# Optimization experiments

Measured on AMD Instinct MI355X. Metric: run time of the kernel, lower is better.

Reference implementation:

```python
"""One trunk layer (DEPTH layers) of a hybrid diffusion / flow-matching backbone, run for two request groups with shared weights.

Per layer (adaLN-modulated, pre-RMSNorm, plain residual adds):
  x += 1/2 * gate1 * SwiGLU_1(mod(RMSNorm(x)))            (macaron half-step FFN)
  x += gate2 * Mixer(mod(RMSNorm(x)))                     (parallel gated branches)
  x += 1/2 * gate3 * SwiGLU_2(mod(RMSNorm(x)))            (macaron half-step FFN)
Mixer: one combined input projection, columns split into
  Fourier branch (4 channel groups x 128): Re(2-D DFT over (positions, group channels)), linear map -> D_MODEL
  GLA branch (4 heads, dk=128, dv=256): bidirectional chunked gated linear attention with a low-rank
      data-dependent decay (separate decay parameters per direction), per-head RMSNorm, SiLU output gate,
      linear map -> D_MODEL
  branch gates: per-channel sigmoid gate per branch, weighted sum, one output projection.
Context tokens are modulated by c_ctx and read only context; latent GLA scans start from the
context's final scan state of the same direction; the Fourier branch treats context and latent as
separate sequences. Latent tokens get a fixed 2-D sin-cos grid position embedding at trunk entry.

Inputs:
  x_prompt      (BATCH, SEQ, D_MODEL)         context tokens of new requests
  x_sample      (DEC_BATCH, DEC_SEQ, D_MODEL) noisy latent tokens (grid rows = DEC_SEQ // GRID_W)
  state_gla_fwd (DEC_BATCH, DEPTH, N_HEADS, DK_HEAD, DV_HEAD) cached final forward context GLA state
  state_gla_bwd (DEC_BATCH, DEPTH, N_HEADS, DK_HEAD, DV_HEAD) cached final backward context GLA state
  c             (DEC_BATCH, D_MODEL)          conditioning vectors
  c_ctx         (D_MODEL,)                    learned context conditioning vector
  ... weights (leading DEPTH dim where per-layer)
Output tuple:
  (y_prompt      (BATCH, SEQ, D_MODEL),
   y_sample      (DEC_BATCH, DEC_SEQ, D_MODEL),
   new_state_fwd (BATCH, DEPTH, N_HEADS, DK_HEAD, DV_HEAD),
   new_state_bwd (BATCH, DEPTH, N_HEADS, DK_HEAD, DV_HEAD))
"""
import jax, jax.numpy as jnp
from jax import lax

D_MODEL = 1024
BATCH = 16
SEQ = 256
DEPTH = 1
DEC_BATCH = 4
DEC_SEQ = 4096

GRID_W = 64
N_FOURIER_GROUPS = 4
FOURIER_GROUP_W = 128
D_FOURIER = N_FOURIER_GROUPS * FOURIER_GROUP_W
N_HEADS = 4
DK_HEAD = 128
DV_HEAD = 256
DK_TOT = N_HEADS * DK_HEAD
DV_TOT = N_HEADS * DV_HEAD
GATE_RANK = 16
GATE_TEMP = 16.0
CHUNK = 32
D_FF = 2816
N_MOD = 9
RMS_EPS = 1e-6
POS_BASE = 10000.0
IN_COLS = D_FOURIER + 2 * DK_TOT + 2 * DV_TOT + 2 * GATE_RANK + 2 * D_MODEL


def rms_norm(x, gain):
    x32 = x.astype(jnp.float32)
    y = x32 * lax.rsqrt(jnp.mean(x32 * x32, axis=-1, keepdims=True) + RMS_EPS)
    return (y * gain.astype(jnp.float32)).astype(x.dtype)


def modulate(h, shift, scale):
    return h * (1.0 + scale) + shift


def swiglu(h, w_gate, w_up, w_down):
    return (jax.nn.silu(h @ w_gate) * (h @ w_up)) @ w_down


def grid_pos_embed(n_tokens, dtype):
    rows = n_tokens // GRID_W
    row = jnp.repeat(jnp.arange(rows, dtype=jnp.float32), GRID_W)
    col = jnp.tile(jnp.arange(GRID_W, dtype=jnp.float32), rows)
    n_freq = D_MODEL // 4
    omega = POS_BASE ** (-jnp.arange(n_freq, dtype=jnp.float32) / n_freq)
    ra = row[:, None] * omega
    ca = col[:, None] * omega
    return jnp.concatenate([jnp.sin(ra), jnp.cos(ra), jnp.sin(ca), jnp.cos(ca)], axis=-1).astype(dtype)


def fourier_mix(f):
    B, T, _ = f.shape
    g = f.astype(jnp.float32).reshape(B, T, N_FOURIER_GROUPS, FOURIER_GROUP_W).transpose(0, 2, 1, 3)
    m = jnp.fft.fft2(g, norm="ortho").real
    return m.transpose(0, 2, 1, 3).reshape(B, T, D_FOURIER)


def _to_chunks(x):
    B, T, H, d = x.shape
    return x.reshape(B, T // CHUNK, CHUNK, H, d).transpose(1, 0, 3, 2, 4)


def gla_chunked(q, k, v, log_a, s0):
    """Gated linear attention S_t = diag(a_t) S_{t-1} + k_t^T v_t, o_t = q_t S_t, evaluated chunkwise.
    q, k, log_a: (B, T, H, DK_HEAD); v: (B, T, H, DV_HEAD); s0: (B, H, DK_HEAD, DV_HEAD).
    Returns o (B, T, H, DV_HEAD) and final state (B, H, DK_HEAD, DV_HEAD), float32."""
    B, T = q.shape[0], q.shape[1]
    mask = jnp.tril(jnp.ones((CHUNK, CHUNK), dtype=bool))[:, :, None]

    def step(S, inp):
        qc, kc, vc, ac = inp
        b = jnp.cumsum(ac, axis=2)
        o_inter = jnp.einsum('bhid,bhdv->bhiv', qc * jnp.exp(b), S)
        diff = b[:, :, :, None, :] - b[:, :, None, :, :]
        decay = jnp.where(mask, jnp.exp(jnp.minimum(diff, 0.0)), 0.0)
        scores = jnp.einsum('bhid,bhjd,bhijd->bhij', qc, kc, decay)
        o_intra = jnp.einsum('bhij,bhjv->bhiv', scores, vc)
        b_last = b[:, :, -1, :]
        S_new = jnp.exp(b_last)[..., None] * S + jnp.einsum(
            'bhjd,bhjv->bhdv', kc * jnp.exp(b_last[:, :, None, :] - b), vc)
        return S_new, o_inter + o_intra

    s_final, o = lax.scan(step, s0.astype(jnp.float32),
                          (_to_chunks(q), _to_chunks(k), _to_chunks(v), _to_chunks(log_a)))
    o = o.transpose(1, 0, 3, 2, 4).reshape(B, T, N_HEADS, DV_HEAD)
    return o, s_final


def mixer(h, s_fwd, s_bwd, w_in, w_alpha_fwd, b_alpha_fwd, w_alpha_bwd, b_alpha_bwd,
          gla_norm, w_proj_fourier, w_proj_gla, w_out):
    B, T, _ = h.shape
    z = h @ w_in
    cuts = [D_FOURIER, D_FOURIER + DK_TOT, D_FOURIER + 2 * DK_TOT, D_FOURIER + 2 * DK_TOT + DV_TOT,
            D_FOURIER + 2 * DK_TOT + 2 * DV_TOT, D_FOURIER + 2 * DK_TOT + 2 * DV_TOT + 2 * GATE_RANK]
    f, q, k, v, r, a_lr, g = jnp.split(z, cuts, axis=-1)

    branch_a = fourier_mix(f).astype(h.dtype) @ w_proj_fourier

    qh = q.astype(jnp.float32).reshape(B, T, N_HEADS, DK_HEAD) * (DK_HEAD ** -0.5)
    kh = k.astype(jnp.float32).reshape(B, T, N_HEADS, DK_HEAD)
    vh = v.astype(jnp.float32).reshape(B, T, N_HEADS, DV_HEAD)
    a32 = a_lr.astype(jnp.float32)
    la_f = jax.nn.log_sigmoid(a32[..., :GATE_RANK] @ w_alpha_fwd.astype(jnp.float32)
                              + b_alpha_fwd.astype(jnp.float32)) / GATE_TEMP
    la_b = jax.nn.log_sigmoid(a32[..., GATE_RANK:] @ w_alpha_bwd.astype(jnp.float32)
                              + b_alpha_bwd.astype(jnp.float32)) / GATE_TEMP
    la_f = la_f.reshape(B, T, N_HEADS, DK_HEAD)
    la_b = la_b.reshape(B, T, N_HEADS, DK_HEAD)
    o_f, sf = gla_chunked(qh, kh, vh, la_f, s_fwd)
    o_b, sb = gla_chunked(jnp.flip(qh, 1), jnp.flip(kh, 1), jnp.flip(vh, 1), jnp.flip(la_b, 1), s_bwd)
    o = o_f + jnp.flip(o_b, 1)
    o = o * lax.rsqrt(jnp.mean(o * o, axis=-1, keepdims=True) + RMS_EPS)
    o = o.reshape(B, T, DV_TOT) * gla_norm.astype(jnp.float32)
    o = (o * jax.nn.silu(r.astype(jnp.float32))).astype(h.dtype)
    branch_b = o @ w_proj_gla

    g_a, g_b = jnp.split(jax.nn.sigmoid(g), 2, axis=-1)
    y = (g_a * branch_a + g_b * branch_b) @ w_out
    return y, sf, sb


def trunk_layer(x, mod, s_fwd, s_bwd, norm_ffn1, w_ffn1_gate, w_ffn1_up, w_ffn1_down,
                norm_mix, w_in, w_alpha_fwd, b_alpha_fwd, w_alpha_bwd, b_alpha_bwd, gla_norm,
                w_proj_fourier, w_proj_gla, w_out, norm_ffn2, w_ffn2_gate, w_ffn2_up, w_ffn2_down):
    sh1, sc1, gt1, sh2, sc2, gt2, sh3, sc3, gt3 = jnp.split(mod, N_MOD, axis=-1)
    h = modulate(rms_norm(x, norm_ffn1), sh1, sc1)
    x = x + (0.5 * gt1 * swiglu(h, w_ffn1_gate, w_ffn1_up, w_ffn1_down)).astype(x.dtype)
    h = modulate(rms_norm(x, norm_mix), sh2, sc2).astype(x.dtype)
    y, sf, sb = mixer(h, s_fwd, s_bwd, w_in, w_alpha_fwd, b_alpha_fwd, w_alpha_bwd, b_alpha_bwd,
                      gla_norm, w_proj_fourier, w_proj_gla, w_out)
    x = x + (gt2 * y).astype(x.dtype)
    h = modulate(rms_norm(x, norm_ffn2), sh3, sc3)
    x = x + (0.5 * gt3 * swiglu(h, w_ffn2_gate, w_ffn2_up, w_ffn2_down)).astype(x.dtype)
    return x, sf, sb


def setup_inputs(seed: int = 0) -> dict:
    key = jax.random.key(seed)
    ks = jax.random.split(key, 32)
    L, D = DEPTH, D_MODEL

    def nrm(k, shape, scale):
        return jax.random.normal(k, shape, jnp.float32) * scale

    def gain(k, shape):
        return 1.0 + 0.02 * jax.random.normal(k, shape, jnp.float32)

    st_shape = (DEC_BATCH, L, N_HEADS, DK_HEAD, DV_HEAD)
    return {
        "x_prompt": nrm(ks[0], (BATCH, SEQ, D), 1.0),
        "x_sample": nrm(ks[1], (DEC_BATCH, DEC_SEQ, D), 1.0),
        "state_gla_fwd": nrm(ks[2], st_shape, 1.0),
        "state_gla_bwd": nrm(ks[3], st_shape, 1.0),
        "c": nrm(ks[4], (DEC_BATCH, D), 1.0),
        "c_ctx": nrm(ks[5], (D,), 1.0),
        "w_ada": nrm(ks[6], (L, D, N_MOD * D), D ** -0.5),
        "b_ada": nrm(ks[7], (L, N_MOD * D), 0.02),
        "norm_ffn1": gain(ks[8], (L, D)),
        "w_ffn1_gate": nrm(ks[9], (L, D, D_FF), D ** -0.5),
        "w_ffn1_up": nrm(ks[10], (L, D, D_FF), D ** -0.5),
        "w_ffn1_down": nrm(ks[11], (L, D_FF, D), D_FF ** -0.5),
        "norm_mix": gain(ks[12], (L, D)),
        "w_in": nrm(ks[13], (L, D, IN_COLS), D ** -0.5),
        "w_alpha_fwd": nrm(ks[14], (L, GATE_RANK, DK_TOT), GATE_RANK ** -0.5),
        "b_alpha_fwd": nrm(ks[15], (L, DK_TOT), 0.1),
        "w_alpha_bwd": nrm(ks[16], (L, GATE_RANK, DK_TOT), GATE_RANK ** -0.5),
        "b_alpha_bwd": nrm(ks[17], (L, DK_TOT), 0.1),
        "gla_norm": gain(ks[18], (L, DV_TOT)),
        "w_proj_fourier": nrm(ks[19], (L, D_FOURIER, D), D_FOURIER ** -0.5),
        "w_proj_gla": nrm(ks[20], (L, DV_TOT, D), DV_TOT ** -0.5),
        "w_out": nrm(ks[21], (L, D, D), D ** -0.5),
        "norm_ffn2": gain(ks[22], (L, D)),
        "w_ffn2_gate": nrm(ks[23], (L, D, D_FF), D ** -0.5),
        "w_ffn2_up": nrm(ks[24], (L, D, D_FF), D ** -0.5),
        "w_ffn2_down": nrm(ks[25], (L, D_FF, D), D_FF ** -0.5),
        "final_norm": gain(ks[26], (D,)),
    }


def reference(x_prompt, x_sample, state_gla_fwd, state_gla_bwd, c, c_ctx, w_ada, b_ada,
              norm_ffn1, w_ffn1_gate, w_ffn1_up, w_ffn1_down, norm_mix, w_in,
              w_alpha_fwd, b_alpha_fwd, w_alpha_bwd, b_alpha_bwd, gla_norm,
              w_proj_fourier, w_proj_gla, w_out, norm_ffn2, w_ffn2_gate, w_ffn2_up, w_ffn2_down,
              final_norm):
    xc = x_prompt
    xl = x_sample + grid_pos_embed(x_sample.shape[1], x_sample.dtype)
    zero_state = jnp.zeros((x_prompt.shape[0], N_HEADS, DK_HEAD, DV_HEAD), jnp.float32)
    new_fwd, new_bwd = [], []
    for l in range(DEPTH):
        prm = (norm_ffn1[l], w_ffn1_gate[l], w_ffn1_up[l], w_ffn1_down[l], norm_mix[l], w_in[l],
               w_alpha_fwd[l], b_alpha_fwd[l], w_alpha_bwd[l], b_alpha_bwd[l], gla_norm[l],
               w_proj_fourier[l], w_proj_gla[l], w_out[l], norm_ffn2[l], w_ffn2_gate[l],
               w_ffn2_up[l], w_ffn2_down[l])
        mod_ctx = (jax.nn.silu(c_ctx) @ w_ada[l] + b_ada[l])[None, None, :]
        mod_lat = (jax.nn.silu(c) @ w_ada[l] + b_ada[l])[:, None, :]
        xc, sf, sb = trunk_layer(xc, mod_ctx, zero_state, zero_state, *prm)
        new_fwd.append(sf)
        new_bwd.append(sb)
        xl, _, _ = trunk_layer(xl, mod_lat, state_gla_fwd[:, l], state_gla_bwd[:, l], *prm)
    y_prompt = rms_norm(xc, final_norm)
    y_sample = rms_norm(xl, final_norm)
    new_state_fwd = jnp.stack(new_fwd, axis=1)
    new_state_bwd = jnp.stack(new_bwd, axis=1)
    return (y_prompt, y_sample, new_state_fwd, new_state_bwd)
```

## Files before the change

### kernel.hip

```cpp
#include <hip/hip_runtime.h>
#include <hip/hip_cooperative_groups.h>
#include <cstdio>
namespace cg = cooperative_groups;

#ifndef MULTI_LAUNCH
#define MULTI_LAUNCH 0
#endif

#ifdef ONLY
#define PH_ON(n) ((n)==ONLY)
#else
#define PH_ON(n) 1
#endif
#define DI __device__ __forceinline__
#define LAS __attribute__((address_space(3)))
typedef unsigned short bf16_t;
typedef short bf16x8 __attribute__((ext_vector_type(8)));
typedef short s16x4 __attribute__((ext_vector_type(4)));
typedef float f32x2 __attribute__((ext_vector_type(2)));
typedef float f32x4 __attribute__((ext_vector_type(4)));
typedef float f32x16 __attribute__((ext_vector_type(16)));
typedef unsigned u32x2 __attribute__((ext_vector_type(2)));
typedef unsigned u32x4 __attribute__((ext_vector_type(4)));
typedef __bf16 bf2_t __attribute__((ext_vector_type(2)));

constexpr int MT = 20480, MCTX = 4096, DM = 1024, DFF = 2816;
constexpr size_t MiB = 1048576;
constexpr size_t OFF_WUP = 0, OFF_WDN = 11 * MiB, OFF_WINS = 16 * MiB + MiB / 2, OFF_WINN = 22 * MiB + MiB / 2, OFF_WPF = 29 * MiB, OFF_WPG = 30 * MiB,
                 OFF_WOUT = 32 * MiB, OFF_SMALL = 34 * MiB, POOL = 36 * MiB;
constexpr size_t OFF_MOD = OFF_SMALL, OFF_DBUF = OFF_SMALL + 256 * 1024, OFF_C256 = POOL + 144 * MiB, OFF_S256 = POOL + 146 * MiB;
constexpr size_t P_A = POOL, P_QKV = POOL + 40 * MiB, P_R = POOL + 120 * MiB, P_ALR = POOL + 160 * MiB, P_U = POOL + 163 * MiB, P_FM = POOL + 200 * MiB,
                 P_DFTC = POOL + 40 * MiB, P_DFTS = POOL + 72 * MiB, P_GT = POOL + 104 * MiB, P_ACT = POOL + 40 * MiB, P_ZG = POOL + 40 * MiB, P_PART = POOL + 40 * MiB;
constexpr size_t WS_NEED = 256 * MiB;
constexpr int LDS_BYTES = 131072 + 16;
constexpr size_t OFF_BAR = OFF_SMALL + MiB;
constexpr int NPHASE = 21;

struct Params { const float* in[27]; float* out; unsigned char* ws; int nseq; int seq[47]; };
typedef const __attribute__((address_space(4))) Params CParams;

DI unsigned opq(unsigned o) { asm volatile("" : "+v"(o)); return o; }
DI int TID() { return (int)opq(__builtin_amdgcn_workitem_id_x()); }
DI int BID() { unsigned b = __builtin_amdgcn_workgroup_id_x(); asm volatile("" : "+s"(b)); return (int)b; }
DI unsigned pk2(float a, float b) { f32x2 v = {a, b}; bf2_t r = __builtin_convertvector(v, bf2_t); return __builtin_bit_cast(unsigned, r); }
DI float bflo(unsigned u) { return __uint_as_float(u << 16); }
DI float bfhi(unsigned u) { return __uint_as_float(u & 0xffff0000u); }
DI float bf2f(bf16_t x) { return __uint_as_float(((unsigned)x) << 16); }
DI float siluf_(float x) { return x * __builtin_amdgcn_rcpf(1.f + __expf(-x)); }
DI int modv(int m) { return m < MCTX ? 4 : ((m - MCTX) >> 12); }

DI void tr_tile(LAS float* tl, const float* src, int ld, int k0, int c0, bf16_t* dst, int ldd, int r0, float scale) {
    const int tid = TID();
    { const int i = tid >> 4, j4 = tid & 15;
#pragma unroll
      for (int h = 0; h < 2; ++h) { const f32x4 v = *(const f32x4*)(src + (size_t)(k0 + i + 32 * h) * ld + c0 + 4 * j4); LAS float* d = tl + (i + 32 * h) * 65 + 4 * j4; d[0] = v[0]; d[1] = v[1]; d[2] = v[2]; d[3] = v[3]; } }
    __syncthreads();
    { const int n = tid >> 3, kk = tid & 7; LAS const float* s = tl + (8 * kk) * 65 + n;
      u32x4 o; o[0] = pk2(s[0] * scale, s[65] * scale); o[1] = pk2(s[130] * scale, s[195] * scale); o[2] = pk2(s[260] * scale, s[325] * scale); o[3] = pk2(s[390] * scale, s[455] * scale);
      *(u32x4*)(dst + (size_t)(r0 + n) * ldd + k0 + 8 * kk) = o; }
    __syncthreads();
}
DI void conv_ffn(LAS float* tl, CParams& p, int which, int first, int stride) {
    const float* wg = p.in[which ? 23 : 9]; const float* wu = p.in[which ? 24 : 10]; const float* wd = p.in[which ? 25 : 11];
    bf16_t* wup = (bf16_t*)(p.ws + OFF_WUP); bf16_t* wdn = (bf16_t*)(p.ws + OFF_WDN);
    for (int j = first; j < 1408 + 704; j += stride) {
        if (j < 1408) { const int q = j >> 4, kt = j & 15; const int pp = q >> 2, bj = (q >> 1) & 1, hf = q & 1;
            tr_tile(tl, bj ? wu : wg, DFF, 64 * kt, 128 * pp + 64 * hf, wup, 1024, 64 * q, 1.f); }
        else { const int jj = j - 1408; const int nb = jj / 44, kt = jj % 44; tr_tile(tl, wd, 1024, 64 * kt, 64 * nb, wdn, DFF, 64 * nb, 1.f); }
    }
}
DI void prep_phase(LAS unsigned char* lds, CParams& p) {
    LAS float* tl = (LAS float*)lds;
    const int tid = TID();
    { const float* c = p.in[4]; const float* cctx = p.in[5]; const float* wada = p.in[6]; float* part = (float*)(p.ws + P_PART);
      for (int job = BID(); job < 256; job += gridDim.x) {
          const int ks = job >> 3, cc = job & 7;
          __syncthreads();
          if (tid < 160) { const int v = tid >> 5, kk = tid & 31; const int k = ks * 32 + kk; const float x = (v < 4) ? c[v * 1024 + k] : cctx[k]; tl[tid] = siluf_(x); }
          __syncthreads();
          if (tid < 288) { const int col = cc * 1152 + 4 * tid; f32x4 a0 = {0, 0, 0, 0}, a1 = a0, a2 = a0, a3 = a0, a4 = a0;
#pragma unroll 8
              for (int kk = 0; kk < 32; ++kk) { const f32x4 w = *(const f32x4*)(wada + (size_t)(ks * 32 + kk) * 9216 + col);
                  a0 += tl[kk] * w; a1 += tl[32 + kk] * w; a2 += tl[64 + kk] * w; a3 += tl[96 + kk] * w; a4 += tl[128 + kk] * w; }
              float* o = part + (size_t)(ks * 5) * 9216 + col; *(f32x4*)o = a0; *(f32x4*)(o + 9216) = a1; *(f32x4*)(o + 2 * 9216) = a2; *(f32x4*)(o + 3 * 9216) = a3; *(f32x4*)(o + 4 * 9216) = a4; }
      }
      __syncthreads(); }
    conv_ffn(tl, p, 0, BID(), gridDim.x);
    { const float* win = p.in[13]; bf16_t* wins = (bf16_t*)(p.ws + OFF_WINS); bf16_t* winn = (bf16_t*)(p.ws + OFF_WINN);
      bf16_t* wpf = (bf16_t*)(p.ws + OFF_WPF); bf16_t* wpg = (bf16_t*)(p.ws + OFF_WPG); bf16_t* wout = (bf16_t*)(p.ws + OFF_WOUT);
      for (int j = BID(); j < 512 + 784 + 128 + 256 + 256; j += gridDim.x) {
          if (j < 512) { const int rb = j >> 4, kt = j & 15; tr_tile(tl, win, 5664, 64 * kt, 512 + 64 * rb, wins, 1024, 1024 + 64 * rb, rb < 8 ? 0.08838834764831845f : 1.f); }
          else if (j < 1296) { const int jj = j - 512; const int rb = jj >> 4, kt = jj & 15; const int c0 = rb < 16 ? 2560 + 64 * rb : (rb < 48 ? 3616 + 64 * (rb - 16) : 3584);
              tr_tile(tl, win, 5664, 64 * kt, c0, winn, 1024, 64 * rb, 1.f); }
          else if (j < 1424) { const int jj = j - 1296; const int rb = jj >> 3, kt = jj & 7; tr_tile(tl, p.in[19], 1024, 64 * kt, 64 * rb, wpf, 1536, 64 * rb, 1.f); }
          else if (j < 1680) { const int jj = j - 1424; const int rb = jj >> 4, kt = jj & 15; tr_tile(tl, p.in[20], 1024, 64 * kt, 64 * rb, wpf + 512, 1536, 64 * rb, 1.f); }
          else { const int jj = j - 1680; const int rb = jj >> 4, kt = jj & 15; tr_tile(tl, p.in[21], 1024, 64 * kt, 64 * rb, wout, 1024, 64 * rb, 1.f); }
      }
      LAS float* wf = tl; LAS float* ct = tl + 64 * 129; LAS float* st = ct + 128;
      for (int j = BID(); j < 128; j += gridDim.x) {
          const int kt = j >> 3, g = (j >> 1) & 3, lh = j & 1;
          __syncthreads();
          if (tid < 128) { float s, c; sincospif((float)tid * (1.f / 64.f), &s, &c); ct[tid] = c; st[tid] = s; }
#pragma unroll
          for (int i = 0; i < 4; ++i) { const int e = tid + 512 * i; const int r = e >> 5, c4 = e & 31; const f32x4 v = *(const f32x4*)(win + (size_t)(64 * kt + r) * 5664 + g * 128 + 4 * c4);
              LAS float* d = wf + r * 129 + 4 * c4; d[0] = v[0]; d[1] = v[1]; d[2] = v[2]; d[3] = v[3]; }
          __syncthreads();
          const int w = tid >> 6, k = tid & 63; const int l0 = 64 * lh + 8 * w;
          float ac[8], as[8];
#pragma unroll
          for (int i = 0; i < 8; ++i) { ac[i] = 0.f; as[i] = 0.f; }
          for (int c = 0; c < 128; ++c) { const float x = wf[k * 129 + c];
#pragma unroll
              for (int i = 0; i < 8; ++i) { const int idx = (c * (l0 + i)) & 127; ac[i] += x * ct[idx]; as[i] += x * st[idx]; } }
#pragma unroll
          for (int i = 0; i < 8; ++i) { const int row = g * 128 + l0 + i; const unsigned a = pk2(ac[i], -as[i]);
              wins[(size_t)row * 1024 + 64 * kt + k] = (bf16_t)(a & 0xffffu); wins[(size_t)(512 + row) * 1024 + 64 * kt + k] = (bf16_t)(a >> 16); }
      }
    }
}
DI void modreduce_phase(CParams& p) {
    const float* part = (const float*)(p.ws + P_PART); const float* bada = p.in[7]; float* mod = (float*)(p.ws + OFF_MOD);
    for (int i = BID() * 512 + TID(); i < 5 * 9216; i += gridDim.x * 512) { const int v = i / 9216, col = i - v * 9216; float s = bada[col];
        for (int ks = 0; ks < 32; ++ks) s += part[(size_t)(ks * 5 + v) * 9216 + col];
        mod[i] = s; }
}
template <int MODE, int NR> DI void norm_rows(CParams& p, int m0, int stride, const f32x4 (&x)[NR][4], const f32x4 (&gain)[4], bf16_t* hbuf) {
    const int lane = TID() & 63;
    float ss[NR];
#pragma unroll
    for (int r = 0; r < NR; ++r) { ss[r] = 0.f;
#pragma unroll
        for (int i = 0; i < 4; ++i) ss[r] += x[r][i][0] * x[r][i][0] + x[r][i][1] * x[r][i][1] + x[r][i][2] * x[r][i][2] + x[r][i][3] * x[r][i][3]; }
#pragma unroll
    for (int o = 32; o >= 1; o >>= 1)
#pragma unroll
        for (int r = 0; r < NR; ++r) ss[r] += __shfl_xor(ss[r], o);
    if (MODE == 3) {
#pragma unroll
        for (int r = 0; r < NR; ++r) { const int m = m0 + r * stride; const float rinv = rsqrtf(ss[r] * (1.f / 1024.f) + 1e-6f); float* xo = p.out + (size_t)m * 1024;
#pragma unroll
            for (int i = 0; i < 4; ++i) *(f32x4*)(xo + 256 * i + 4 * lane) = x[r][i] * rinv * gain[i]; }
    } else {
        u32x2 hv[NR][4];
#pragma unroll
        for (int r = 0; r < NR; ++r) { const int m = m0 + r * stride; const float rinv = rsqrtf(ss[r] * (1.f / 1024.f) + 1e-6f);
            const float* md = (const float*)(p.ws + OFF_MOD) + modv(m) * 9216 + MODE * 3072;
#pragma unroll
            for (int i = 0; i < 4; ++i) { const int c = 256 * i + 4 * lane; const f32x4 sh = *(const f32x4*)(md + c), sc = *(const f32x4*)(md + 1024 + c);
                const f32x4 y = x[r][i] * rinv * gain[i] * (1.f + sc) + sh; hv[r][i][0] = pk2(y[0], y[1]); hv[r][i][1] = pk2(y[2], y[3]); } }
#pragma unroll
        for (int r = 0; r < NR; ++r) { const int m = m0 + r * stride;
#pragma unroll
            for (int i = 0; i < 4; ++i) { const int c = 256 * i + 4 * lane;
                if (MODE == 0) *(f32x4*)(p.out + (size_t)m * 1024 + c) = x[r][i];
                *(u32x2*)(hbuf + (size_t)m * 1024 + c) = hv[r][i]; } }
    }
}
template <int MODE> DI void norm_phase(CParams& p) {
    const int lane = TID() & 63; const int wg = BID() * 8 + (TID() >> 6), nw = gridDim.x * 8;
    const float* gsrc = p.in[MODE == 0 ? 8 : (MODE == 1 ? 12 : (MODE == 2 ? 22 : 26))];
    f32x4 gain[4];
#pragma unroll
    for (int i = 0; i < 4; ++i) gain[i] = *(const f32x4*)(gsrc + 256 * i + 4 * lane);
    bf16_t* hbuf = (bf16_t*)(p.ws + P_A);
    if (MODE == 0) {
        for (int j = wg; j < 2048 + 4096; j += nw) {
            if (j < 2048) { f32x4 x[2][4];
#pragma unroll
                for (int r = 0; r < 2; ++r)
#pragma unroll
                    for (int i = 0; i < 4; ++i) x[r][i] = *(const f32x4*)(p.in[0] + (size_t)(2 * j + r) * 1024 + 256 * i + 4 * lane);
                norm_rows<0, 2>(p, 2 * j, 1, x, gain, hbuf);
            } else {
                const int s = j - 2048; const float row = (float)(s >> 6), col = (float)(s & 63);
                f32x4 x[4][4];
#pragma unroll
                for (int b = 0; b < 4; ++b)
#pragma unroll
                    for (int i = 0; i < 4; ++i) x[b][i] = *(const f32x4*)(p.in[1] + ((size_t)b * 4096 + s) * 1024 + 256 * i + 4 * lane);
                f32x4 pe[4];
#pragma unroll
                for (int e = 0; e < 4; ++e) { const float om = expf(-(float)(4 * lane + e) * (9.210340371976184f / 256.f)); float sr, cr, sc, cc; sincosf(row * om, &sr, &cr); sincosf(col * om, &sc, &cc);
                    pe[0][e] = sr; pe[1][e] = cr; pe[2][e] = sc; pe[3][e] = cc; }
#pragma unroll
                for (int b = 0; b < 4; ++b)
#pragma unroll
                    for (int i = 0; i < 4; ++i) x[b][i] += pe[i];
                norm_rows<0, 4>(p, 4096 + s, 4096, x, gain, hbuf);
            }
        }
    } else {
        for (int j = wg; j < MT / 5; j += nw) { f32x4 x[5][4];
#pragma unroll
            for (int r = 0; r < 5; ++r)
#pragma unroll
                for (int i = 0; i < 4; ++i) x[r][i] = *(const f32x4*)(p.out + (size_t)(5 * j + r) * 1024 + 256 * i + 4 * lane);
            norm_rows<MODE, 5>(p, 5 * j, 1, x, gain, hbuf); }
    }
}
DI void dftgen_phase(LAS unsigned char* lds, CParams& p) {
    LAS float* tab = (LAS float*)lds; const int tid = TID();
    __syncthreads();
    for (int i = tid; i < 4096; i += 512) tab[i] = cospif((float)i * (1.f / 2048.f));
    __syncthreads();
    bf16_t* C = (bf16_t*)(p.ws + P_DFTC); bf16_t* S = (bf16_t*)(p.ws + P_DFTS);
    for (int i = BID() * 512 + tid; i < 4096 * 512; i += gridDim.x * 512) { const int k = i >> 9, t0 = (i & 511) * 8; float c[8], s[8];
#pragma unroll
        for (int e = 0; e < 8; ++e) { const int m = (k * (t0 + e)) & 4095; c[e] = tab[m]; s[e] = tab[(m - 1024) & 4095]; }
        u32x4 oc, os;
#pragma unroll
        for (int e = 0; e < 4; ++e) { oc[e] = pk2(c[2 * e], c[2 * e + 1]); os[e] = pk2(s[2 * e], s[2 * e + 1]); }
        *(u32x4*)(C + (size_t)k * 4096 + t0) = oc; *(u32x4*)(S + (size_t)k * 4096 + t0) = os; }
    bf16_t* C2 = (bf16_t*)(p.ws + OFF_C256); bf16_t* S2 = (bf16_t*)(p.ws + OFF_S256);
    for (int i = BID() * 512 + tid; i < 256 * 32; i += gridDim.x * 512) { const int k = i >> 5, t0 = (i & 31) * 8; float c[8], s[8];
#pragma unroll
        for (int e = 0; e < 8; ++e) { const int m = ((k * (t0 + e)) & 255) * 16; c[e] = tab[m]; s[e] = tab[(m - 1024) & 4095]; }
        u32x4 oc, os;
#pragma unroll
        for (int e = 0; e < 4; ++e) { oc[e] = pk2(c[2 * e], c[2 * e + 1]); os[e] = pk2(s[2 * e], s[2 * e + 1]); }
        *(u32x4*)(C2 + (size_t)k * 4096 + t0) = oc; *(u32x4*)(S2 + (size_t)k * 4096 + t0) = os; }
}
constexpr int HTB = 128 * 64 * 2;
DI int lds_byte(int r, int c) { const int st = (r >> 4) * 2 + (c >> 5), rr = r & 15, cc = c & 31, ob = rr * 64 + cc * 2; return st * 1024 + (ob ^ (((ob >> 9) & 1) << 5)); }
DI void stage_rc(int b, int& R, int& C) { const int st = b / 1024, sb = b % 1024, swz = sb ^ (((sb >> 9) & 1) << 5); R = (st >> 1) * 16 + swz / 64; C = (st & 1) * 32 + (swz % 64) / 2; }
DI int perm32(int rho) { const int n = rho >> 4, i = rho & 15; return 8 * (i >> 2) + 4 * n + (i & 3); }
DI void tile_map(int L, int nM, int nN, int& pm, int& pn) {
    const int nwg = nM * nN; int wgid = L; { const int q = nwg / 8, r = nwg % 8, xcd = wgid % 8, off = wgid / 8; wgid = (xcd < r ? xcd * (q + 1) : r * (q + 1) + (xcd - r) * q) + off; }
    const int nig = 8 * nN, gid = wgid / nig, fm = gid * 8, gsz = (nM - fm) < 8 ? (nM - fm) : 8;
    pm = fm + ((wgid % nig) % gsz); pn = (wgid % nig) / gsz;
}
struct UD { const char* A[2]; const char* B[2]; int lda[2], ldb[2], nt[2]; int nseg, pm, pn, ty; };
enum { K_UP = 0, K_RES = 1, K_SW = 2, K_IN2 = 3, K_PL = 4, K_DFT = 5, K_PROJ = 6, K_RESD = 7 };
template <int KIND> struct KLd { static constexpr int A = 1024, B = 1024; };
template <> struct KLd<K_RESD> { static constexpr int A = DFF, B = DFF; };
template <> struct KLd<K_DFT> { static constexpr int A = 4096, B = MT; };
template <> struct KLd<K_PROJ> { static constexpr int A = 0, B = 1536; };
struct GP { const bf16_t* A; const bf16_t* B; int K; int gtoff; float scale; };

template <int KIND> DI bool get_unit(CParams& p, const GP& g, int L, UD& u) {
    u.nseg = 1; u.ty = 0; u.A[1] = nullptr; u.B[1] = nullptr; u.lda[1] = 0; u.ldb[1] = 0; u.nt[1] = 0;
    if (KIND == K_UP) { if (L >= 80 * 22) return false; tile_map(L, 80, 22, u.pm, u.pn); u.A[0] = (const char*)(g.A + (size_t)u.pm * 256 * 1024); u.B[0] = (const char*)(g.B + (size_t)u.pn * 256 * 1024); u.lda[0] = u.ldb[0] = 1024; u.nt[0] = 16; return true; }
    if (KIND == K_RES || KIND == K_RESD) { if (L >= 80 * 4) return false; tile_map(L, 80, 4, u.pm, u.pn); u.A[0] = (const char*)(g.A + (size_t)u.pm * 256 * g.K); u.B[0] = (const char*)(g.B + (size_t)u.pn * 256 * g.K); u.lda[0] = u.ldb[0] = g.K; u.nt[0] = g.K / 64; return true; }
    if (KIND == K_SW) { if (L >= 5 * 80) return false; if (L < 320) tile_map(L, 4, 80, u.pm, u.pn); else { u.pm = 4; u.pn = L - 320; }
        u.A[0] = (u.pm < 4) ? (const char*)((const bf16_t*)(p.ws + OFF_WINS) + (size_t)u.pm * 256 * 1024) : (const char*)((const bf16_t*)(p.ws + OFF_WINN) + (size_t)12 * 256 * 1024); u.B[0] = (const char*)((const bf16_t*)(p.ws + P_A) + (size_t)u.pn * 256 * 1024); u.lda[0] = u.ldb[0] = 1024; u.nt[0] = 16; return true; }
    if (KIND == K_IN2) { if (L >= 640 + 320) return false; u.lda[0] = u.ldb[0] = 1024; u.nt[0] = 16; const bf16_t* h2 = (const bf16_t*)(p.ws + P_A);
        if (L < 640) { tile_map(L, 8, 80, u.pm, u.pn); u.ty = 0; u.A[0] = (const char*)((const bf16_t*)(p.ws + OFF_WINS) + (size_t)(4 + u.pm) * 256 * 1024); u.B[0] = (const char*)(h2 + (size_t)u.pn * 256 * 1024); }
        else { tile_map(L - 640, 80, 4, u.pm, u.pn); u.ty = 1; u.A[0] = (const char*)(h2 + (size_t)u.pm * 256 * 1024); u.B[0] = (const char*)((const bf16_t*)(p.ws + OFF_WINN) + (size_t)u.pn * 256 * 1024); }
        return true; }
    if (KIND == K_PL) { if (L >= 80 * 8) return false; tile_map(L, 80, 8, u.pm, u.pn); u.A[0] = (const char*)((const bf16_t*)(p.ws + P_A) + (size_t)u.pm * 256 * 1024); u.B[0] = (const char*)((const bf16_t*)(p.ws + OFF_WINN) + (size_t)(4 + u.pn) * 256 * 1024); u.lda[0] = u.ldb[0] = 1024; u.nt[0] = 16; return true; }
    if (KIND == K_DFT) { if (L >= 160) return false; u.nseg = 2; const bf16_t* gT = (const bf16_t*)(p.ws + P_GT);
        if (L < 128) { const int b = L >> 5, r = L & 31; u.pm = r >> 1; u.pn = r & 1; u.ty = b;
            u.A[0] = (const char*)((const bf16_t*)(p.ws + P_DFTC) + (size_t)u.pm * 256 * 4096); u.A[1] = (const char*)((const bf16_t*)(p.ws + P_DFTS) + (size_t)u.pm * 256 * 4096); u.lda[0] = u.lda[1] = 4096;
            u.B[0] = (const char*)(gT + (size_t)(u.pn * 256) * MT + MCTX + b * 4096); u.B[1] = (const char*)(gT + (size_t)(512 + u.pn * 256) * MT + MCTX + b * 4096); u.ldb[0] = u.ldb[1] = MT; u.nt[0] = u.nt[1] = 64; }
        else { const int j = L - 128; const int b = j >> 1; u.pm = 0; u.pn = j & 1; u.ty = 4 + b;
            u.A[0] = (const char*)(p.ws + OFF_C256); u.A[1] = (const char*)(p.ws + OFF_S256); u.lda[0] = u.lda[1] = 4096;
            u.B[0] = (const char*)(gT + (size_t)(u.pn * 256) * MT + b * 256); u.B[1] = (const char*)(gT + (size_t)(512 + u.pn * 256) * MT + b * 256); u.ldb[0] = u.ldb[1] = MT; u.nt[0] = u.nt[1] = 4; }
        return true; }
    if (KIND == K_PROJ) { if (L >= 80 * 4) return false; tile_map(L, 80, 4, u.pm, u.pn); u.nseg = 2;
        u.A[0] = (const char*)((const bf16_t*)(p.ws + P_FM) + (size_t)u.pm * 256 * 512); u.B[0] = (const char*)((const bf16_t*)(p.ws + OFF_WPF) + (size_t)u.pn * 256 * 1536); u.lda[0] = 512; u.ldb[0] = 1536; u.nt[0] = 8;
        u.A[1] = (const char*)((const bf16_t*)(p.ws + P_R) + (size_t)u.pm * 256 * 1024); u.B[1] = (const char*)((const bf16_t*)(p.ws + OFF_WPF) + (size_t)u.pn * 256 * 1536 + 512); u.lda[1] = 1024; u.ldb[1] = 1536; u.nt[1] = 16; return true; }
    return false;
}
DI u32x4 pack8(const f32x4& a, const f32x4& b) { u32x4 o; o[0] = pk2(a[0], a[1]); o[1] = pk2(a[2], a[3]); o[2] = pk2(b[0], b[1]); o[3] = pk2(b[2], b[3]); return o; }
template <int KIND> DI void gemm_mid(CParams& p, f32x4 (&acc)[2][2][4][2], const UD& u, int wr, int wc, int fr, int fq) {
    if (KIND == K_PROJ) {
        const char* zg = (const char*)(p.ws + P_ZG);
        const unsigned o0 = (unsigned)(((u.pm * 256 + wr * 64 + fr) * 2048 + u.pn * 256 + wc * 32 + 8 * fq) * 2);
#pragma unroll
        for (int ai = 0; ai < 2; ++ai)
#pragma unroll
            for (int m = 0; m < 4; ++m) {
#pragma unroll
                for (int bj = 0; bj < 2; ++bj) { const unsigned o = opq(o0 + (unsigned)(((ai * 128 + m * 16) * 2048 + bj * 128) * 2));
                    const u32x4 ga = *(const u32x4*)(zg + o), gb = *(const u32x4*)(zg + o + 2048);
#pragma unroll
                    for (int e = 0; e < 4; ++e) { const float a0 = bflo(ga[e]), a1 = bfhi(ga[e]), b0 = bflo(gb[e]), b1 = bfhi(gb[e]);
                        acc[ai][bj][m][e >> 1][(e & 1) * 2] *= (1.f + __expf(-b0)) * __builtin_amdgcn_rcpf(1.f + __expf(-a0)); acc[ai][bj][m][e >> 1][(e & 1) * 2 + 1] *= (1.f + __expf(-b1)) * __builtin_amdgcn_rcpf(1.f + __expf(-a1)); }
                    asm volatile("" : "+v"(acc[ai][bj][m][0]), "+v"(acc[ai][bj][m][1]) :: "memory"); } }
    }
}
template <int KIND> DI void gemm_epi(CParams& p, const GP& g, f32x4 (&acc)[2][2][4][2], const UD& u, int wr, int wc, int fr, int fq) {
    const int r0 = u.pm * 256 + wr * 64 + fr, c0 = u.pn * 256 + wc * 32 + 8 * fq;
    if (KIND == K_UP) {
        bf16_t* act = (bf16_t*)(p.ws + P_ACT);
#pragma unroll
        for (int ai = 0; ai < 2; ++ai)
#pragma unroll
            for (int m = 0; m < 4; ++m) { f32x4 a, b;
#pragma unroll
                for (int e = 0; e < 4; ++e) { a[e] = siluf_(acc[ai][0][m][0][e]) * acc[ai][1][m][0][e]; b[e] = siluf_(acc[ai][0][m][1][e]) * acc[ai][1][m][1][e]; }
                *(u32x4*)(act + (size_t)(r0 + ai * 128 + m * 16) * DFF + u.pn * 128 + wc * 32 + 8 * fq) = pack8(a, b); }
    } else if (KIND == K_RES || KIND == K_RESD) {
        const float* gt = (const float*)(p.ws + OFF_MOD) + (u.pm < 16 ? 4 : ((u.pm - 16) >> 4)) * 9216 + g.gtoff;
#pragma unroll
        for (int bj = 0; bj < 2; ++bj)
#pragma unroll
            for (int n = 0; n < 2; ++n) { const int col = c0 + bj * 128 + 4 * n; const f32x4 gv = *(const f32x4*)(gt + col) * g.scale;
#pragma unroll
                for (int ai = 0; ai < 2; ++ai)
#pragma unroll
                    for (int m = 0; m < 4; ++m) { float* xp = p.out + (size_t)(r0 + ai * 128 + m * 16) * 1024 + col; f32x4 xv = *(const f32x4*)xp; xv += gv * acc[ai][bj][m][n]; *(f32x4*)xp = xv; } }
    } else if (KIND == K_SW && u.pm == 4) {
        if (wr == 0) { float* alrT = (float*)(p.ws + P_ALR);
#pragma unroll
            for (int m = 0; m < 2; ++m)
#pragma unroll
                for (int bj = 0; bj < 2; ++bj)
#pragma unroll
                    for (int n = 0; n < 2; ++n) *(f32x4*)(alrT + (size_t)(m * 16 + fr) * MT + c0 + bj * 128 + 4 * n) = acc[0][bj][m][n];
        }
    } else if (KIND == K_SW || (KIND == K_IN2 && u.ty == 0)) {
        bf16_t* dst = (KIND == K_SW) ? (bf16_t*)(p.ws + P_GT) : (bf16_t*)(p.ws + P_QKV);
#pragma unroll
        for (int ai = 0; ai < 2; ++ai)
#pragma unroll
            for (int m = 0; m < 4; ++m)
#pragma unroll
                for (int bj = 0; bj < 2; ++bj) *(u32x4*)(dst + (size_t)(r0 + ai * 128 + m * 16) * MT + c0 + bj * 128) = pack8(acc[ai][bj][m][0], acc[ai][bj][m][1]);
    } else if (KIND == K_IN2) {
        { bf16_t* zr = (bf16_t*)(p.ws + P_R);
#pragma unroll
            for (int ai = 0; ai < 2; ++ai)
#pragma unroll
                for (int m = 0; m < 4; ++m)
#pragma unroll
                    for (int bj = 0; bj < 2; ++bj) *(u32x4*)(zr + (size_t)(r0 + ai * 128 + m * 16) * 1024 + c0 + bj * 128) = pack8(acc[ai][bj][m][0], acc[ai][bj][m][1]);
        }
    } else if (KIND == K_PL) {
        bf16_t* zg = (bf16_t*)(p.ws + P_ZG);
#pragma unroll
        for (int ai = 0; ai < 2; ++ai)
#pragma unroll
            for (int m = 0; m < 4; ++m)
#pragma unroll
                for (int bj = 0; bj < 2; ++bj) *(u32x4*)(zg + (size_t)(r0 + ai * 128 + m * 16) * 2048 + c0 + bj * 128) = pack8(acc[ai][bj][m][0], acc[ai][bj][m][1]);
    } else if (KIND == K_DFT) {
        bf16_t* fm = (bf16_t*)(p.ws + P_FM); const int tok0 = u.ty < 4 ? MCTX + u.ty * 4096 : (u.ty - 4) * 256; const float sc = u.ty < 4 ? 0.001381067932004975f : 0.005524271728019903f;
#pragma unroll
        for (int ai = 0; ai < 2; ++ai)
#pragma unroll
            for (int m = 0; m < 4; ++m)
#pragma unroll
                for (int bj = 0; bj < 2; ++bj) *(u32x4*)(fm + (size_t)(tok0 + r0 + ai * 128 + m * 16) * 512 + c0 + bj * 128) = pack8(acc[ai][bj][m][0] * sc, acc[ai][bj][m][1] * sc);
    } else if (KIND == K_PROJ) {
        const char* zg = (const char*)(p.ws + P_ZG); char* mg = (char*)(p.ws + P_A);
        const unsigned o0 = (unsigned)((r0 * 2048 + c0) * 2), q0 = (unsigned)((r0 * 1024 + c0) * 2);
#pragma unroll
        for (int ai = 0; ai < 2; ++ai)
#pragma unroll
            for (int m = 0; m < 4; ++m) {
#pragma unroll
                for (int bj = 0; bj < 2; ++bj) { const unsigned o = opq(o0 + (unsigned)(((ai * 128 + m * 16) * 2048 + bj * 128) * 2)), q = opq(q0 + (unsigned)(((ai * 128 + m * 16) * 1024 + bj * 128) * 2));
                    const u32x4 gb = *(const u32x4*)(zg + o + 2048); f32x4 a, b;
#pragma unroll
                    for (int e = 0; e < 2; ++e) { a[2 * e] = acc[ai][bj][m][0][2 * e] * __builtin_amdgcn_rcpf(1.f + __expf(-bflo(gb[e]))); a[2 * e + 1] = acc[ai][bj][m][0][2 * e + 1] * __builtin_amdgcn_rcpf(1.f + __expf(-bfhi(gb[e])));
                        b[2 * e] = acc[ai][bj][m][1][2 * e] * __builtin_amdgcn_rcpf(1.f + __expf(-bflo(gb[2 + e]))); b[2 * e + 1] = acc[ai][bj][m][1][2 * e + 1] * __builtin_amdgcn_rcpf(1.f + __expf(-bfhi(gb[2 + e]))); }
                    *(u32x4*)(mg + q) = pack8(a, b); }
                asm volatile("" ::: "memory"); }
    }
}

template <int KIND> DI void gemm_phase(LAS unsigned char* lds, CParams& p, const GP g) {
    const int tid = TID(), wid = __builtin_amdgcn_readfirstlane(tid >> 6), lane = tid & 63, wr = wid >> 2, wc = wid & 3, fr = lane & 15, fq = lane >> 4;
    constexpr int LDA = KLd<KIND>::A, LDB = KLd<KIND>::B;
    int RA2[2], C2[2]; unsigned voffA[2], voffB[2];
#pragma unroll
    for (int i = 0; i < 2; ++i) { int R, C; stage_rc(tid * 16 + i * 8192, R, C); RA2[i] = R * 2; C2[i] = C * 2; voffA[i] = (unsigned)(R * 2 * LDA + C * 2); voffB[i] = (unsigned)(((R & ~31) + perm32(R & 31)) * 2 * LDB + C * 2); }
    const unsigned ldsw = (unsigned)wid * 1024u;
    const int aoff = lds_byte(wr * 64 + fr, fq * 8), boff = lds_byte(wc * 32 + fr, fq * 8);
#define G_SA(b, h) (((b) * 2 + (h)) * HTB)
#define G_SB(b, h) ((4 + (b) * 2 + (h)) * HTB)
#define G_STAGE_A(bufoff, gbase, ld) do { _Pragma("unroll") for (int _i = 0; _i < 2; ++_i) { unsigned _o; if (LDA != 0) { _o = voffA[_i]; asm volatile("" : "+v"(_o)); } else asm volatile("v_mad_u32_u24 %0, %1, %2, %3" : "=v"(_o) : "v"(RA2[_i]), "s"(ld), "v"(C2[_i])); \
        __builtin_amdgcn_global_load_lds((const unsigned*)((const char*)(gbase) + _o), (LAS unsigned*)(lds + (bufoff) + ldsw + _i * 8192), 16, 0, 0); } } while (0)
#define G_STAGE_B(bufoff, gbase) do { _Pragma("unroll") for (int _i = 0; _i < 2; ++_i) { unsigned _o = voffB[_i]; asm volatile("" : "+v"(_o)); \
        __builtin_amdgcn_global_load_lds((const unsigned*)((const char*)(gbase) + _o), (LAS unsigned*)(lds + (bufoff) + ldsw + _i * 8192), 16, 0, 0); } } while (0)
#define G_LDA(dst, b, h) do { _Pragma("unroll") for (int m = 0; m < 4; ++m) _Pragma("unroll") for (int k = 0; k < 2; ++k) dst[m][k] = *(const LAS bf16x8*)(lds + G_SA(b, h) + aoff + m * 2048 + k * 1024); } while (0)
#define G_LDB(dst, b, h) do { _Pragma("unroll") for (int n = 0; n < 2; ++n) _Pragma("unroll") for (int k = 0; k < 2; ++k) dst[n][k] = *(const LAS bf16x8*)(lds + G_SB(b, h) + boff + n * 2048 + k * 1024); } while (0)
#define G_MMA(ai, bj, At, Bt) do { __builtin_amdgcn_s_setprio(1); _Pragma("unroll") for (int m = 0; m < 4; ++m) _Pragma("unroll") for (int n = 0; n < 2; ++n) _Pragma("unroll") for (int k = 0; k < 2; ++k) \
        acc[ai][bj][m][n] = __builtin_amdgcn_mfma_f32_16x16x32_bf16(Bt[n][k], At[m][k], acc[ai][bj][m][n], 0, 0, 0); __builtin_amdgcn_s_setprio(0); } while (0)
#define G_WAIT_V(n) asm volatile("s_waitcnt vmcnt(" #n ")" ::: "memory")
#define G_WAIT_L(n) asm volatile("s_waitcnt lgkmcnt(" #n ")" ::: "memory")
#define G_BAR __builtin_amdgcn_s_barrier()
#define G_SCHED __builtin_amdgcn_sched_barrier(0)
    const int G = gridDim.x, cblk = BID();
    UD cu; int ui = 0;
    if (!get_unit<KIND>(p, g, cblk, cu)) return;
    f32x4 acc[2][2][4][2];
#pragma unroll
    for (int a = 0; a < 2; ++a)
#pragma unroll
        for (int b = 0; b < 2; ++b)
#pragma unroll
            for (int m = 0; m < 4; ++m)
#pragma unroll
                for (int n = 0; n < 2; ++n) acc[a][b][m][n] = (f32x4){0.f, 0.f, 0.f, 0.f};
    bf16x8 At[4][2], B0[2][2], B1[2][2];
    const char* cA = cu.A[0]; const char* cB = cu.B[0]; int clda = (LDA != 0) ? LDA : cu.lda[0], nt = cu.nt[0];
    {   const size_t hA = (size_t)clda * 256, hB = (size_t)LDB * 256;
        G_STAGE_B(G_SB(0, 0), cB); G_STAGE_A(G_SA(0, 0), cA, clda); G_STAGE_B(G_SB(0, 1), cB + hB); G_STAGE_A(G_SA(0, 1), cA + hA, clda);
        if (wr == 1) G_BAR;
        G_WAIT_V(4); G_BAR;
        G_STAGE_B(G_SB(1, 0), cB + 128); G_STAGE_A(G_SA(1, 0), cA + 128, clda); G_STAGE_B(G_SB(1, 1), cB + hB + 128);
        G_WAIT_V(6); G_BAR; }
    constexpr int NSEG = (KIND == K_DFT || KIND == K_PROJ) ? 2 : 1;
    for (;;) {
        bool has_next = true;
#pragma unroll
        for (int sg = 0; sg < NSEG; ++sg) {
            const char* nA; const char* nB; int nlda, nnt;
            if (sg + 1 < NSEG) { nA = cu.A[1]; nB = cu.B[1]; nlda = cu.lda[1]; nnt = cu.nt[1]; }
            else { UD nu; has_next = get_unit<KIND>(p, g, (ui + 1) * G + cblk, nu);
                if (has_next) { nA = nu.A[0]; nB = nu.B[0]; nlda = nu.lda[0]; nnt = nu.nt[0]; } else { nA = cA; nB = cB; nlda = clda; nnt = nt; } }
            if (LDA != 0) nlda = LDA;
            const size_t chA = (size_t)clda * 256;
            for (int t = 0; t < nt; t += 2) {
                const bool last = (t == nt - 2);
                const char* a1 = cA + (size_t)(t + 1) * 128;
                const char* a2 = last ? nA : cA + (size_t)(t + 2) * 128; const char* b2 = last ? nB : cB + (size_t)(t + 2) * 128;
                const int lda2 = (LDA != 0) ? LDA : (last ? nlda : clda); const size_t hA2 = (size_t)lda2 * 256, hB2 = (size_t)LDB * 256;
                const char* a3 = a2 + 128; const char* b3 = b2 + 128;
                G_LDB(B0, 0, 0); G_SCHED; G_LDA(At, 0, 0); G_STAGE_A(G_SA(1, 1), a1 + chA, clda);
                G_WAIT_L(8); G_BAR; G_WAIT_L(0); G_MMA(0, 0, At, B0); G_BAR; G_SCHED;
                G_LDB(B1, 0, 1); G_STAGE_B(G_SB(0, 0), b2);
                G_BAR; G_WAIT_L(0); G_MMA(0, 1, At, B1); G_BAR;
                G_LDA(At, 0, 1); G_STAGE_A(G_SA(0, 0), a2, lda2);
                G_BAR; G_WAIT_L(0); G_MMA(1, 0, At, B0); G_BAR; G_SCHED;
                G_STAGE_B(G_SB(0, 1), b2 + hB2);
                G_WAIT_V(6); G_BAR; G_MMA(1, 1, At, B1); G_BAR;
                G_LDB(B0, 1, 0); G_SCHED; G_LDA(At, 1, 0); G_STAGE_A(G_SA(0, 1), a2 + hA2, lda2);
                G_WAIT_L(8); G_BAR; G_WAIT_L(0); G_MMA(0, 0, At, B0); G_BAR; G_SCHED;
                G_LDB(B1, 1, 1); G_STAGE_B(G_SB(1, 0), b3);
                G_BAR; G_WAIT_L(0); G_MMA(0, 1, At, B1); G_BAR;
                G_LDA(At, 1, 1); G_STAGE_A(G_SA(1, 0), a3, lda2);
                G_BAR; G_WAIT_L(0); G_MMA(1, 0, At, B0); G_BAR; G_SCHED;
                G_STAGE_B(G_SB(1, 1), b3 + hB2);
                G_WAIT_V(6); G_BAR; G_MMA(1, 1, At, B1); G_BAR;
            }
            if (sg + 1 < NSEG) gemm_mid<KIND>(p, acc, cu, wr, wc, fr, fq); else gemm_epi<KIND>(p, g, acc, cu, wr, wc, fr, fq);
            cA = nA; cB = nB; clda = nlda; nt = nnt;
        }
        if (!has_next) break;
#pragma unroll
        for (int a = 0; a < 2; ++a)
#pragma unroll
            for (int b = 0; b < 2; ++b)
#pragma unroll
                for (int m = 0; m < 4; ++m)
#pragma unroll
                    for (int n = 0; n < 2; ++n) acc[a][b][m][n] = (f32x4){0.f, 0.f, 0.f, 0.f};
        ++ui; get_unit<KIND>(p, g, ui * G + cblk, cu);
    }
    G_WAIT_V(0);
    if (wr == 0) G_BAR;
    G_BAR;
}

constexpr int QS = 136, KS = 40;
#define MFMA32(a, b, c) __builtin_amdgcn_mfma_f32_32x32x16_bf16((a), (b), (c), 0, 0, 0)
DI bf16x8 packS(const f32x16& x, int kk) { u32x4 o; o[0] = pk2(x[8 * kk], x[8 * kk + 1]); o[1] = pk2(x[8 * kk + 2], x[8 * kk + 3]); o[2] = pk2(x[8 * kk + 4], x[8 * kk + 5]); o[3] = pk2(x[8 * kk + 6], x[8 * kk + 7]); return __builtin_bit_cast(bf16x8, o); }
template <int MODE, int DIR> DI void gla_phase(LAS unsigned char* lds, CParams& p) {
    LAS float* a_s = (LAS float*)lds; LAS float* eb_s = (LAS float*)(lds + 8192); LAS float* red = (LAS float*)(lds + 10240); LAS float* dsum = (LAS float*)(lds + 12288);
    LAS bf16_t* qts = (LAS bf16_t*)(lds + 14336); LAS bf16_t* kts = (LAS bf16_t*)(lds + 49152); LAS bf16_t* khs = (LAS bf16_t*)(lds + 83968);
    const int tid = TID(), w = tid >> 6, lane = tid & 63, r32 = lane & 31, hh = lane >> 5, cg = tid >> 7, c = tid & 127;
    const bf16_t* qkvT = (const bf16_t*)(p.ws + P_QKV); const float* alr = (const float*)(p.ws + P_ALR); bf16_t* Ub = (bf16_t*)(p.ws + P_U); float* Dbuf = (float*)(p.ws + OFF_DBUF);
    bf16_t* of = (bf16_t*)(p.ws + P_A); bf16_t* zr = (bf16_t*)(p.ws + P_R);
    const int nitems = (MODE == 1) ? 256 : 320; constexpr int dir = DIR;
    for (int it = BID(); it < nitems; it += gridDim.x) {
        int h, b, isctx, m0, slot;
        if (MODE == 1) { const int sg = it & 15; h = (it >> 4) & 3; b = it >> 6; isctx = 0; slot = ((b * 4 + h) * 2 + dir) * 16 + sg; m0 = MCTX + 4096 * b + 256 * (dir ? 15 - sg : sg); }
        else {
            if (it < 64) { isctx = 1; b = it >> 2; h = it & 3; m0 = 256 * b; slot = -1; }
            else { const int j = it - 64; const int sg = j & 15; h = (j >> 4) & 3; b = j >> 6; isctx = 0; slot = ((b * 4 + h) * 2 + dir) * 16 + sg; m0 = MCTX + 4096 * b + 256 * (dir ? 15 - sg : sg); } }
        const float* walpha = p.in[dir ? 16 : 14]; const float* balpha = p.in[dir ? 17 : 15];
        f32x16 S[4];
        if (MODE != 1 && slot >= 0) {
#pragma unroll
            for (int d = 0; d < 4; ++d)
#pragma unroll
                for (int q = 0; q < 16; ++q) { const char* up = (const char*)(Ub + ((size_t)slot * 8 + __builtin_amdgcn_readfirstlane(w)) * 4096 + (16 * d + q) * 64); S[d][q] = bf2f(*(const bf16_t*)(up + opq((unsigned)lane * 2u))); }
        } else {
#pragma unroll
            for (int d = 0; d < 4; ++d)
#pragma unroll
                for (int q = 0; q < 16; ++q) S[d][q] = 0.f;
        }
        float dacc = 0.f;
#pragma unroll 1
        for (int g = 0; g < 2; ++g) {
            const int gbase = m0 + 128 * (dir ? 1 - g : g);
            { const int r = tid >> 5, t4 = tid & 31; *(LAS f32x4*)(a_s + r * 128 + 4 * t4) = *(const f32x4*)(alr + (size_t)(dir * 16 + r) * MT + gbase + 4 * t4); }
            __syncthreads();
            {
                float wv[16];
#pragma unroll
                for (int r = 0; r < 16; ++r) wv[r] = walpha[r * 512 + h * 128 + c];
                const float bias = balpha[h * 128 + c];
                const int ci = dir ? 7 - (4 * g + cg) : 4 * g + cg; const int tb = m0 + 32 * ci; const int loc = tb - gbase;
                u32x4 kq[4], qq[4];
                const char* kbase = (const char*)(qkvT + (size_t)(512 + h * 128) * MT + tb); const char* qbase = (const char*)(qkvT + (size_t)(h * 128) * MT + tb);
                const unsigned coff = opq((unsigned)c * (unsigned)(MT * 2));
#pragma unroll
                for (int i = 0; i < 4; ++i) { kq[i] = *(const u32x4*)(kbase + coff + 16 * i); if (MODE != 1) qq[i] = *(const u32x4*)(qbase + coff + 16 * i); }
                float run = 0.f;
#pragma unroll
                for (int i4s = 0; i4s < 4; ++i4s) { const int i4 = DIR ? 3 - i4s : i4s; float khv[8];
#pragma unroll
                    for (int hs = 0; hs < 2; ++hs) { const int hf = DIR ? 1 - hs : hs; f32x4 xv = {bias, bias, bias, bias};
#pragma unroll
                        for (int r = 0; r < 16; ++r) xv += *(LAS const f32x4*)(a_s + r * 128 + loc + 8 * i4 + 4 * hf) * wv[r];
#pragma unroll
                        for (int es = 0; es < 4; ++es) { const int e4 = DIR ? 3 - es : es; const int e = 4 * hf + e4; const int i = 8 * i4 + e; const float x = xv[e4];
                            const float ls = fminf(x, 0.f) - __logf(1.f + __expf(-fabsf(x)));
                            run += ls * (1.f / 16.f);
                            const float kv = (e & 1) ? bfhi(kq[i4][e >> 1]) : bflo(kq[i4][e >> 1]);
                            const float kd = kv * __expf(-run); khv[e] = kd;
                            if (MODE != 1) { const float qv = (e & 1) ? bfhi(qq[i4][e >> 1]) : bflo(qq[i4][e >> 1]);
                                const unsigned pq = pk2(qv * __expf(run), kd);
                                qts[(cg * 32 + i) * QS + c] = (bf16_t)(pq & 0xffffu); kts[(cg * 32 + i) * QS + c] = (bf16_t)(pq >> 16); } }
                        asm volatile("" ::: "memory"); }
                    u32x4 kh; kh[0] = pk2(khv[0], khv[1]); kh[1] = pk2(khv[2], khv[3]); kh[2] = pk2(khv[4], khv[5]); kh[3] = pk2(khv[6], khv[7]);
                    *(LAS u32x4*)(khs + (cg * 128 + c) * KS + 8 * i4) = kh; }
                const float tot = run; dacc += tot;
                eb_s[cg * 128 + c] = __expf(tot);
            }
            bf16x8 vnx[2];
            {
                const int ci0 = dir ? 7 - 4 * g : 4 * g; const char* vb0 = (const char*)(qkvT + (size_t)(1024 + h * 256) * MT + m0 + 32 * ci0); const unsigned vo = opq((unsigned)(32 * w + r32) * (unsigned)(MT * 2) + 8u * hh);
#pragma unroll
                for (int kk = 0; kk < 2; ++kk) { const s16x4 lo = *(const s16x4*)(vb0 + vo + 32 * kk), hi = *(const s16x4*)(vb0 + vo + 32 * kk + 16); vnx[kk] = __builtin_shufflevector(lo, hi, 0, 1, 2, 3, 4, 5, 6, 7); } }
            __syncthreads();
#pragma unroll 1
            for (int s = 0; s < 4; ++s) {
                const int ci = dir ? 7 - (4 * g + s) : 4 * g + s; const int tb = m0 + 32 * ci;
                const char* vbase = (const char*)(qkvT + (size_t)(1024 + h * 256) * MT + tb);
                const unsigned voff = opq((unsigned)(32 * w + r32) * (unsigned)(MT * 2) + 8u * hh);
                const char* obase = (const char*)(of + (size_t)tb * 1024 + h * 256); const char* rbase = (const char*)(zr + (size_t)tb * 1024 + h * 256);
                const unsigned ooff = opq((unsigned)((r32 * 1024 + 32 * w + 4 * hh) * 2));
                bf16x8 vf[2]; vf[0] = vnx[0]; vf[1] = vnx[1];
                if (s < 3) { const int cin = dir ? ci - 1 : ci + 1; const char* vbn = vbase + (cin - ci) * 64;
#pragma unroll
                    for (int kk = 0; kk < 2; ++kk) { const s16x4 lo = *(const s16x4*)(vbn + voff + 32 * kk), hi = *(const s16x4*)(vbn + voff + 32 * kk + 16); vnx[kk] = __builtin_shufflevector(lo, hi, 0, 1, 2, 3, 4, 5, 6, 7); } }
                f32x16 O;
                if (MODE != 1) {
                    LAS const bf16_t* kt_ = kts + (s * 32 + r32) * QS; LAS const bf16_t* qt_ = qts + (s * 32 + r32) * QS;
                    f32x16 PT;
#pragma unroll
                    for (int q = 0; q < 16; ++q) { PT[q] = 0.f; O[q] = 0.f; }
#pragma unroll
                    for (int ks = 0; ks < 8; ++ks) { const bf16x8 A = *(LAS const bf16x8*)(kt_ + 16 * ks + 8 * hh), B = *(LAS const bf16x8*)(qt_ + 16 * ks + 8 * hh); PT = MFMA32(A, B, PT); }
                    { const int rl = (int)opq((unsigned)r32) - 4 * hh;
#pragma unroll
                    for (int q = 0; q < 16; ++q) { const int j = 8 * (q >> 2) + (q & 3); const bool keep = dir ? (j >= rl) : (j <= rl); PT[q] = keep ? PT[q] : 0.f; } }
#pragma unroll
                    for (int d = 0; d < 4; ++d)
#pragma unroll
                        for (int kk = 0; kk < 2; ++kk) { const s16x4 lo = *(LAS const s16x4*)(qt_ + 32 * d + 16 * kk + 4 * hh), hi = *(LAS const s16x4*)(qt_ + 32 * d + 16 * kk + 8 + 4 * hh);
                            O = MFMA32(packS(S[d], kk), __builtin_shufflevector(lo, hi, 0, 1, 2, 3, 4, 5, 6, 7), O); }
#pragma unroll
                    for (int kk = 0; kk < 2; ++kk) O = MFMA32(vf[kk], packS(PT, kk), O);
                }
#pragma unroll
                for (int d = 0; d < 4; ++d) {
                    LAS const bf16_t* kh = khs + (s * 128 + 32 * d + r32) * KS;
#pragma unroll
                    for (int kk = 0; kk < 2; ++kk) { const s16x4 lo = *(LAS const s16x4*)(kh + 16 * kk + 4 * hh), hi = *(LAS const s16x4*)(kh + 16 * kk + 8 + 4 * hh);
                        S[d] = MFMA32(__builtin_shufflevector(lo, hi, 0, 1, 2, 3, 4, 5, 6, 7), vf[kk], S[d]); }
#pragma unroll
                    for (int g4 = 0; g4 < 4; ++g4) { const f32x4 ev = *(LAS const f32x4*)(eb_s + s * 128 + 32 * d + 8 * g4 + 4 * hh);
#pragma unroll
                        for (int r = 0; r < 4; ++r) S[d][4 * g4 + r] *= ev[r]; }
                }
                if (MODE == 2) {
#pragma unroll
                    for (int g4 = 0; g4 < 4; ++g4) { u32x2 o2; o2[0] = pk2(O[4 * g4], O[4 * g4 + 1]); o2[1] = pk2(O[4 * g4 + 2], O[4 * g4 + 3]);
                        *(u32x2*)(const_cast<char*>(obase) + ooff + 16 * g4) = o2; }
                }
                if (MODE == 3) {
                    const int par = s & 1; float ov[16]; float ss = 0.f;
#pragma unroll
                    for (int g4 = 0; g4 < 4; ++g4) { const u32x2 f = *(const u32x2*)(obase + ooff + 16 * g4);
                        ov[4 * g4] = O[4 * g4] + bflo(f[0]); ov[4 * g4 + 1] = O[4 * g4 + 1] + bfhi(f[0]); ov[4 * g4 + 2] = O[4 * g4 + 2] + bflo(f[1]); ov[4 * g4 + 3] = O[4 * g4 + 3] + bfhi(f[1]); }
#pragma unroll
                    for (int q = 0; q < 16; ++q) ss += ov[q] * ov[q];
                    ss += __shfl_xor(ss, 32);
                    if (hh == 0) red[(par * 8 + w) * 32 + r32] = ss;
                    __syncthreads();
                    float tot = 0.f;
#pragma unroll
                    for (int w2 = 0; w2 < 8; ++w2) tot += red[(par * 8 + w2) * 32 + r32];
                    const float rinv = rsqrtf(tot * (1.f / 256.f) + 1e-6f);
#pragma unroll
                    for (int g4 = 0; g4 < 4; ++g4) { const int dv0 = h * 256 + 32 * w + 8 * g4 + 4 * hh; const f32x4 gn = *(const f32x4*)(p.in[18] + dv0);
                        char* rp = const_cast<char*>(rbase) + ooff + 16 * g4; const u32x2 rr = *(const u32x2*)rp;
                        u32x2 o2; o2[0] = pk2(ov[4 * g4] * rinv * gn[0] * siluf_(bflo(rr[0])), ov[4 * g4 + 1] * rinv * gn[1] * siluf_(bfhi(rr[0])));
                        o2[1] = pk2(ov[4 * g4 + 2] * rinv * gn[2] * siluf_(bflo(rr[1])), ov[4 * g4 + 3] * rinv * gn[3] * siluf_(bfhi(rr[1])));
                        *(u32x2*)rp = o2; }
                }
            }
        }
        if (MODE == 1) {
#pragma unroll
            for (int d = 0; d < 4; ++d)
#pragma unroll
                for (int q = 0; q < 16; q += 2) { const unsigned u2 = pk2(S[d][q], S[d][q + 1]); char* up = (char*)(Ub + ((size_t)slot * 8 + __builtin_amdgcn_readfirstlane(w)) * 4096 + (16 * d + q) * 64); const unsigned lo = opq((unsigned)lane * 2u);
                    *(bf16_t*)(up + lo) = (bf16_t)(u2 & 0xffffu); *(bf16_t*)(up + 128 + lo) = (bf16_t)(u2 >> 16); }
            dsum[cg * 128 + c] = dacc;
            __syncthreads();
            if (tid < 128) Dbuf[slot * 128 + tid] = __expf(dsum[tid] + dsum[128 + tid] + dsum[256 + tid] + dsum[384 + tid]);
        } else if (isctx) {
            float* so = p.out + (size_t)MT * 1024 + (size_t)dir * 2097152 + (size_t)(b * 4 + h) * 128 * 256;
#pragma unroll
            for (int d = 0; d < 4; ++d)
#pragma unroll
                for (int q = 0; q < 16; ++q) { char* sp = (char*)(so + (size_t)(32 * d + 8 * (q >> 2) + (q & 3)) * 256); *(float*)(sp + opq((unsigned)((4 * hh * 256 + 32 * w + r32) * 4))) = S[d][q]; }
        }
        __syncthreads();
    }
}
DI void gla_pass2(CParams& p) {
    bf16_t* Ub = (bf16_t*)(p.ws + P_U); const float* Dbuf = (const float*)(p.ws + OFF_DBUF);
    for (int gid = BID() * 512 + TID(); gid < 131072; gid += gridDim.x * 512) {
        const int bhd = gid >> 12, rem = gid & 4095, w = rem >> 9, reg = (rem >> 3) & 63, l8 = rem & 7;
        const int d = reg >> 4, q = reg & 15, hh = l8 >> 2; const int dk = 32 * d + 8 * (q >> 2) + 4 * hh + (q & 3), dv0 = 32 * w + ((8 * l8) & 31);
        const int b = bhd >> 3, h = (bhd >> 1) & 3, dir = bhd & 1;
        const float* s0 = p.in[dir ? 3 : 2] + ((size_t)(b * 4 + h) * 128 + dk) * 256 + dv0;
        float cy[8]; { const f32x4 x0 = *(const f32x4*)s0, x1 = *(const f32x4*)(s0 + 4); cy[0] = x0[0]; cy[1] = x0[1]; cy[2] = x0[2]; cy[3] = x0[3]; cy[4] = x1[0]; cy[5] = x1[1]; cy[6] = x1[2]; cy[7] = x1[3]; }
        for (int sg = 0; sg < 16; ++sg) { bf16_t* sp = Ub + ((size_t)(bhd * 16 + sg) * 8 + w) * 4096 + reg * 64 + 8 * l8; const u32x4 u = *(const u32x4*)sp; const float D = Dbuf[(bhd * 16 + sg) * 128 + dk];
            u32x4 o; o[0] = pk2(cy[0], cy[1]); o[1] = pk2(cy[2], cy[3]); o[2] = pk2(cy[4], cy[5]); o[3] = pk2(cy[6], cy[7]); *(u32x4*)sp = o;
#pragma unroll
            for (int e = 0; e < 4; ++e) { cy[2 * e] = D * cy[2 * e] + bflo(u[e]); cy[2 * e + 1] = D * cy[2 * e + 1] + bfhi(u[e]); } }
    }
}


#define XB_TMO      128
#define XB_XCNT(j)  (256  + 64 * (j))
#define XB_XSUB(j)  (1280 + 64 * (j))
#define XB_XGEN(j)  (2304 + 64 * (j))
#define XB_TOP      3328
#define XB_TOPGEN   3392
#define XCD_BAR_WORDS 3456
#define XB_SPIN_CAP (1u << 20)
DI unsigned xb_ld(unsigned* p)              { return __hip_atomic_load(p, __ATOMIC_RELAXED, __HIP_MEMORY_SCOPE_AGENT); }
DI unsigned xb_add(unsigned* p, unsigned v) { return __hip_atomic_fetch_add(p, v, __ATOMIC_RELAXED, __HIP_MEMORY_SCOPE_AGENT); }
DI unsigned xb_xcc_id() { return (unsigned)__builtin_amdgcn_s_getreg((3 << 11) | 20) & 0xFu; }
#define XB_SPIN(cond, bar) do { unsigned _sp = 0; while (cond) { __builtin_amdgcn_s_sleep(1); \
    if ((++_sp & 255u) == 0u) { if (xb_ld(&(bar)[XB_TMO])) break; if (_sp > XB_SPIN_CAP) { atomicAdd(&(bar)[XB_TMO], 1u); break; } } } } while (0)
struct XcdBarrier { unsigned* bar; unsigned x; volatile LAS unsigned* st; };
DI XcdBarrier xcd_barrier_post(unsigned* bar, volatile LAS unsigned* st) {
    XcdBarrier b; b.bar = bar; b.x = xb_xcc_id(); b.st = st;
    if (threadIdx.x == 0) (void)xb_add(&bar[XB_XCNT(b.x)], 1u);
    return b;
}
DI void xcd_barrier_complete(unsigned* bar, unsigned x, unsigned& nloc, unsigned& nx) {
    const unsigned G = gridDim.x * gridDim.y * gridDim.z;
    unsigned sum, cnt, mine, sp = 0u;
    for (;;) {
        sum = 0u; cnt = 0u; mine = 0u;
#pragma unroll
        for (unsigned j = 0; j < 16; ++j) { const unsigned c = xb_ld(&bar[XB_XCNT(j)]); sum += c; cnt += (c > 0u) ? 1u : 0u; mine = (j == x) ? c : mine; }
        if (sum == G) break;
        __builtin_amdgcn_s_sleep(1);
        if ((++sp & 255u) == 0u) { if (xb_ld(&bar[XB_TMO])) break; if (sp > XB_SPIN_CAP) { atomicAdd(&bar[XB_TMO], 1u); break; } }
    }
    nloc = mine > 0u ? mine : 1u; nx = cnt > 0u ? cnt : 1u;
}
DI void xcd_barrier(const XcdBarrier& b) {
    asm volatile("s_waitcnt vmcnt(0)" ::: "memory");
    __syncthreads();
    if (threadIdx.x == 0) {
        unsigned* bar = b.bar;
        __builtin_amdgcn_s_waitcnt(0);
        unsigned nloc = b.st[0], nx = b.st[1];
        if (nloc == 0u) { xcd_barrier_complete(bar, b.x, nloc, nx); b.st[0] = nloc; b.st[1] = nx; }
        const unsigned old = xb_add(&bar[XB_XSUB(b.x)], 1u);
        const unsigned gen = old / nloc;
        if (old + 1u == (gen + 1u) * nloc) {
            __builtin_amdgcn_fence(__ATOMIC_RELEASE, "agent");
            asm volatile("s_waitcnt vmcnt(0)" ::: "memory");
            const unsigned og = xb_add(&bar[XB_TOP], 1u);
            const unsigned tg = og / nx;
            if (og + 1u == (tg + 1u) * nx) xb_add(&bar[XB_TOPGEN], 1u);
            else XB_SPIN(xb_ld(&bar[XB_TOPGEN]) == tg, bar);
            __builtin_amdgcn_fence(__ATOMIC_ACQUIRE, "agent");
            xb_add(&bar[XB_XGEN(b.x)], 1u);
            asm volatile("s_waitcnt vmcnt(0)" ::: "memory");
        } else {
            XB_SPIN(xb_ld(&bar[XB_XGEN(b.x)]) == gen, bar);
            __builtin_amdgcn_fence(__ATOMIC_ACQUIRE, "agent");
            asm volatile("s_waitcnt vmcnt(0)" ::: "memory");
        }
    }
    __syncthreads();
}

__global__ void __launch_bounds__(512, 2) fwd_megakernel(Params p_arg) {
    extern __shared__ __attribute__((aligned(16))) unsigned char shm[];
    LAS unsigned char* lds = (LAS unsigned char*)shm;
    cg::grid_group grid = cg::this_grid();
    volatile LAS unsigned* xst = (volatile LAS unsigned*)(lds + 131072);
    if (threadIdx.x == 0) { xst[0] = 0u; xst[1] = 0u; }
    __syncthreads();
    const XcdBarrier xb = xcd_barrier_post((unsigned*)(p_arg.ws + OFF_BAR), xst);
    const int nseq = p_arg.nseq;
    for (int si = 0; si < nseq; ++si) {
        unsigned long long kp = (unsigned long long)__builtin_amdgcn_kernarg_segment_ptr(); asm volatile("" : "+s"(kp));
        CParams& p = *(CParams*)kp;
        const int ph = p.seq[si];
        const bf16_t* hA = (const bf16_t*)(p.ws + P_A);
        switch (ph) {
        case 0: if (PH_ON(0)) prep_phase(lds, p); break;
        case 1: if (PH_ON(1)) modreduce_phase(p); break;
        case 2: if (PH_ON(2)) norm_phase<0>(p); break;
        case 3: case 18: if (PH_ON(3)) { GP g{hA, (const bf16_t*)(p.ws + OFF_WUP), 1024, 0, 0.f}; gemm_phase<K_UP>(lds, p, g); } break;
        case 4: case 19: if (PH_ON(4)) { GP g{(const bf16_t*)(p.ws + P_ACT), (const bf16_t*)(p.ws + OFF_WDN), DFF, ph == 4 ? 2048 : 8192, 0.5f}; gemm_phase<K_RESD>(lds, p, g); } break;
        case 5: if (PH_ON(5)) { norm_phase<1>(p); dftgen_phase(lds, p); } break;
        case 6: if (PH_ON(6)) { GP g{nullptr, nullptr, 1024, 0, 0.f}; gemm_phase<K_SW>(lds, p, g); } break;
        case 7: if (PH_ON(7)) { GP g{nullptr, nullptr, 0, 0, 0.f}; gemm_phase<K_DFT>(lds, p, g);
                  if (gridDim.x > 160) { if (BID() >= 160) conv_ffn((LAS float*)lds, p, 1, BID() - 160, gridDim.x - 160); } else conv_ffn((LAS float*)lds, p, 1, BID(), gridDim.x); } break;
        case 8: if (PH_ON(8)) { GP g{nullptr, nullptr, 1024, 0, 0.f}; gemm_phase<K_IN2>(lds, p, g); } break;
        case 9: if (PH_ON(9)) { gla_phase<1, 0>(lds, p); gla_phase<1, 1>(lds, p); } break;
        case 10: if (PH_ON(10)) gla_pass2(p); break;
        case 11: if (PH_ON(11)) gla_phase<2, 0>(lds, p); break;
        case 12: if (PH_ON(12)) gla_phase<3, 1>(lds, p); break;
        case 13: if (PH_ON(13)) norm_phase<1>(p); break;
        case 14: if (PH_ON(14)) { GP g{nullptr, nullptr, 1024, 0, 0.f}; gemm_phase<K_PL>(lds, p, g); } break;
        case 15: if (PH_ON(15)) { GP g{nullptr, nullptr, 0, 0, 0.f}; gemm_phase<K_PROJ>(lds, p, g); } break;
        case 16: if (PH_ON(16)) { GP g{hA, (const bf16_t*)(p.ws + OFF_WOUT), 1024, 5120, 1.f}; gemm_phase<K_RES>(lds, p, g); } break;
        case 17: if (PH_ON(17)) norm_phase<2>(p); break;
        case 20: if (PH_ON(20)) norm_phase<3>(p); break;
        default: break;
        }
        if (si + 1 < nseq) { if (si == 0) grid.sync(); else xcd_barrier(xb); }
    }
}

extern "C" void kernel_launch(void* const* d_in, const int* in_sizes, int n_in, void* d_out, int out_size, void* d_ws, size_t ws_size, hipStream_t stream) {
    static int grid_blocks = 0;
    if (grid_blocks == 0) {
        if (n_in != 27 || ws_size < WS_NEED) { fprintf(stderr, "kernel_launch: unexpected n_in %d or ws_size %zu (need %zu)\n", n_in, ws_size, (size_t)WS_NEED); grid_blocks = -1; return; }
        int dev = 0, cus = 0, per_cu = 0;
        hipGetDevice(&dev); hipDeviceGetAttribute(&cus, hipDeviceAttributeMultiprocessorCount, dev);
        if (hipFuncSetAttribute((const void*)fwd_megakernel, hipFuncAttributeMaxDynamicSharedMemorySize, LDS_BYTES) != hipSuccess) { fprintf(stderr, "kernel_launch: hipFuncSetAttribute failed\n"); grid_blocks = -1; return; }
        if (hipOccupancyMaxActiveBlocksPerMultiprocessor(&per_cu, (const void*)fwd_megakernel, 512, LDS_BYTES) != hipSuccess || per_cu < 1) { fprintf(stderr, "kernel_launch: occupancy query failed (%d)\n", per_cu); grid_blocks = -1; return; }
        grid_blocks = cus;
        if (grid_blocks > cus * per_cu) grid_blocks = cus * per_cu;
    }
    if (grid_blocks < 0) return;
    Params p{};
    for (int i = 0; i < 27; ++i) p.in[i] = (const float*)d_in[i];
    p.out = (float*)d_out; p.ws = (unsigned char*)d_ws;
#ifndef PROBE_DUP
#define PROBE_DUP
#endif
    const int dup[] = {-1, PROBE_DUP};
    int n = 0;
    for (int ph = 0; ph < NPHASE; ++ph) { p.seq[n++] = ph; for (unsigned k = 1; k < sizeof(dup) / sizeof(int); ++k) if (dup[k] == ph) p.seq[n++] = ph; }
    if (hipMemsetAsync((unsigned char*)d_ws + OFF_BAR, 0, XCD_BAR_WORDS * 4, stream) != hipSuccess) { fprintf(stderr, "kernel_launch: memset of barrier words failed\n"); return; }
#if MULTI_LAUNCH
    for (int i = 0; i < n; ++i) { Params q = p; q.nseq = 1; q.seq[0] = p.seq[i]; for (int k = 1; k < 47; ++k) q.seq[k] = 0; hipLaunchKernelGGL(fwd_megakernel, dim3(grid_blocks), dim3(512), LDS_BYTES, stream, q); }
#else
    p.nseq = n;
    void* args[] = {&p};
    hipError_t e = hipLaunchCooperativeKernel((const void*)fwd_megakernel, dim3(grid_blocks), dim3(512), args, LDS_BYTES, stream);
    if (e != hipSuccess) fprintf(stderr, "kernel_launch: cooperative launch failed: %s (grid %d)\n", hipGetErrorString(e), grid_blocks);
#endif
}
```

Baseline: 2.065 ms.

## Reschedule megakernel phases: fold DFT symmetry, overlap prep and GEMMs, split norms

Reorders and merges the megakernel's phases. The adaLN modulation reduction now happens inside the prep phase through LDS, which removes a separate reduce phase. Weight conversion and DFT table generation are deferred so they overlap with the first down-projection GEMM on spare blocks. The latent DFT uses a symmetry fold of the input, which halves the DFT table size and the K depth. The in-projection, PL and residual GEMMs are split across block ranges and overlapped with the GLA and norm phases. The cost is a larger workspace, more barrier-sequenced phases and complex hardcoded block partitions that assume a grid of 256.

Result: faster. 1.687 ms (-18.3%).

```diff
diff --git a/kernel.hip b/kernel.hip
--- a/kernel.hip
+++ b/kernel.hip
@@ -28,15 +28,16 @@
 constexpr size_t MiB = 1048576;
 constexpr size_t OFF_WUP = 0, OFF_WDN = 11 * MiB, OFF_WINS = 16 * MiB + MiB / 2, OFF_WINN = 22 * MiB + MiB / 2, OFF_WPF = 29 * MiB, OFF_WPG = 30 * MiB,
                  OFF_WOUT = 32 * MiB, OFF_SMALL = 34 * MiB, POOL = 36 * MiB;
-constexpr size_t OFF_MOD = OFF_SMALL, OFF_DBUF = OFF_SMALL + 256 * 1024, OFF_C256 = POOL + 144 * MiB, OFF_S256 = POOL + 146 * MiB;
-constexpr size_t P_A = POOL, P_QKV = POOL + 40 * MiB, P_R = POOL + 120 * MiB, P_ALR = POOL + 160 * MiB, P_U = POOL + 163 * MiB, P_FM = POOL + 200 * MiB,
-                 P_DFTC = POOL + 40 * MiB, P_DFTS = POOL + 72 * MiB, P_GT = POOL + 104 * MiB, P_ACT = POOL + 40 * MiB, P_ZG = POOL + 40 * MiB, P_PART = POOL + 40 * MiB;
-constexpr size_t WS_NEED = 256 * MiB;
+constexpr size_t OFF_MOD = OFF_SMALL, OFF_DBUF = OFF_SMALL + 256 * 1024;
+constexpr size_t P_A = POOL, P_A1 = POOL + 40 * MiB, P_ACT = POOL + 80 * MiB, P_QKV = POOL + 80 * MiB, P_R = POOL + 160 * MiB, P_ALR = POOL + 200 * MiB, P_FM = POOL + 203 * MiB,
+                 P_U = POOL + 223 * MiB, P_GT = POOL + 255 * MiB, P_DFTC = POOL + 295 * MiB, P_DFTS = POOL + 303 * MiB, P_STASH = POOL + 311 * MiB, OFF_C256 = POOL + 327 * MiB, OFF_S256 = POOL + 328 * MiB,
+                 P_ZG = POOL + 255 * MiB;
+constexpr size_t WS_NEED = 384 * MiB;
 constexpr int LDS_BYTES = 131072 + 16;
 constexpr size_t OFF_BAR = OFF_SMALL + MiB;
 constexpr int NPHASE = 21;
 
-struct Params { const float* in[27]; float* out; unsigned char* ws; int nseq; int seq[47]; };
+struct Params { const float* in[27]; float* out; unsigned char* ws; int nseq; int seq[46]; unsigned amp; };
 typedef const __attribute__((address_space(4))) Params CParams;
 
 DI unsigned opq(unsigned o) { asm volatile("" : "+v"(o)); return o; }
@@ -72,23 +73,31 @@
 DI void prep_phase(LAS unsigned char* lds, CParams& p) {
     LAS float* tl = (LAS float*)lds;
     const int tid = TID();
-    { const float* c = p.in[4]; const float* cctx = p.in[5]; const float* wada = p.in[6]; float* part = (float*)(p.ws + P_PART);
+    { const float* c = p.in[4]; const float* cctx = p.in[5]; const float* wada = p.in[6]; const float* bada = p.in[7]; float* mod = (float*)(p.ws + OFF_MOD);
+      LAS float* sl = tl; LAS float* rd = tl + 5 * 1024;
       for (int job = BID(); job < 256; job += gridDim.x) {
-          const int ks = job >> 3, cc = job & 7;
           __syncthreads();
-          if (tid < 160) { const int v = tid >> 5, kk = tid & 31; const int k = ks * 32 + kk; const float x = (v < 4) ? c[v * 1024 + k] : cctx[k]; tl[tid] = siluf_(x); }
+          for (int i = tid; i < 5 * 1024; i += 512) { const int v = i >> 10, k = i & 1023; sl[i] = siluf_(v < 4 ? c[v * 1024 + k] : cctx[k]); }
           __syncthreads();
-          if (tid < 288) { const int col = cc * 1152 + 4 * tid; f32x4 a0 = {0, 0, 0, 0}, a1 = a0, a2 = a0, a3 = a0, a4 = a0;
-#pragma unroll 8
-              for (int kk = 0; kk < 32; ++kk) { const f32x4 w = *(const f32x4*)(wada + (size_t)(ks * 32 + kk) * 9216 + col);
-                  a0 += tl[kk] * w; a1 += tl[32 + kk] * w; a2 += tl[64 + kk] * w; a3 += tl[96 + kk] * w; a4 += tl[128 + kk] * w; }
-              float* o = part + (size_t)(ks * 5) * 9216 + col; *(f32x4*)o = a0; *(f32x4*)(o + 9216) = a1; *(f32x4*)(o + 2 * 9216) = a2; *(f32x4*)(o + 3 * 9216) = a3; *(f32x4*)(o + 4 * 9216) = a4; }
+          if (tid < 504) { const int col = tid % 36, kg = tid / 36; float a0 = 0.f, a1 = 0.f, a2 = 0.f, a3 = 0.f, a4 = 0.f;
+#pragma unroll 4
+              for (int k = kg; k < 1024; k += 14) { const float w = wada[(size_t)k * 9216 + job * 36 + col]; a0 += sl[k] * w; a1 += sl[1024 + k] * w; a2 += sl[2048 + k] * w; a3 += sl[3072 + k] * w; a4 += sl[4096 + k] * w; }
+              LAS float* o = rd + kg * 180 + col; o[0] = a0; o[36] = a1; o[72] = a2; o[108] = a3; o[144] = a4; }
+          __syncthreads();
+          if (tid < 180) { const int v = tid / 36, col = tid % 36; float sum = bada[job * 36 + col];
+#pragma unroll
+              for (int kg = 0; kg < 14; ++kg) sum += rd[kg * 180 + tid];
+              mod[v * 9216 + job * 36 + col] = sum; }
       }
       __syncthreads(); }
     conv_ffn(tl, p, 0, BID(), gridDim.x);
+}
+DI void prep_b(LAS unsigned char* lds, CParams& p, int first, int stride) {
+    LAS float* tl = (LAS float*)lds;
+    const int tid = TID();
     { const float* win = p.in[13]; bf16_t* wins = (bf16_t*)(p.ws + OFF_WINS); bf16_t* winn = (bf16_t*)(p.ws + OFF_WINN);
       bf16_t* wpf = (bf16_t*)(p.ws + OFF_WPF); bf16_t* wpg = (bf16_t*)(p.ws + OFF_WPG); bf16_t* wout = (bf16_t*)(p.ws + OFF_WOUT);
-      for (int j = BID(); j < 512 + 784 + 128 + 256 + 256; j += gridDim.x) {
+      for (int j = first; j < 512 + 784 + 128 + 256 + 256; j += stride) {
           if (j < 512) { const int rb = j >> 4, kt = j & 15; tr_tile(tl, win, 5664, 64 * kt, 512 + 64 * rb, wins, 1024, 1024 + 64 * rb, rb < 8 ? 0.08838834764831845f : 1.f); }
           else if (j < 1296) { const int jj = j - 512; const int rb = jj >> 4, kt = jj & 15; const int c0 = rb < 16 ? 2560 + 64 * rb : (rb < 48 ? 3616 + 64 * (rb - 16) : 3584);
               tr_tile(tl, win, 5664, 64 * kt, c0, winn, 1024, 64 * rb, 1.f); }
@@ -97,7 +106,7 @@
           else { const int jj = j - 1680; const int rb = jj >> 4, kt = jj & 15; tr_tile(tl, p.in[21], 1024, 64 * kt, 64 * rb, wout, 1024, 64 * rb, 1.f); }
       }
       LAS float* wf = tl; LAS float* ct = tl + 64 * 129; LAS float* st = ct + 128;
-      for (int j = BID(); j < 128; j += gridDim.x) {
+      for (int j = first; j < 128; j += stride) {
           const int kt = j >> 3, g = (j >> 1) & 3, lh = j & 1;
           __syncthreads();
           if (tid < 128) { float s, c; sincospif((float)tid * (1.f / 64.f), &s, &c); ct[tid] = c; st[tid] = s; }
@@ -118,12 +127,7 @@
       }
     }
 }
-DI void modreduce_phase(CParams& p) {
-    const float* part = (const float*)(p.ws + P_PART); const float* bada = p.in[7]; float* mod = (float*)(p.ws + OFF_MOD);
-    for (int i = BID() * 512 + TID(); i < 5 * 9216; i += gridDim.x * 512) { const int v = i / 9216, col = i - v * 9216; float s = bada[col];
-        for (int ks = 0; ks < 32; ++ks) s += part[(size_t)(ks * 5 + v) * 9216 + col];
-        mod[i] = s; }
-}
+DI void modreduce_phase(CParams&) {}
 template <int MODE, int NR> DI void norm_rows(CParams& p, int m0, int stride, const f32x4 (&x)[NR][4], const f32x4 (&gain)[4], bf16_t* hbuf) {
     const int lane = TID() & 63;
     float ss[NR];
@@ -194,31 +198,74 @@
 #pragma unroll
             for (int r = 0; r < 5; ++r)
 #pragma unroll
-                for (int i = 0; i < 4; ++i) x[r][i] = *(const f32x4*)(p.out + (size_t)(5 * j + r) * 1024 + 256 * i + 4 * lane);
+                for (int i = 0; i < 4; ++i) {
+                    if (MODE == 3) x[r][i] = *(const f32x4*)(p.out + (size_t)(5 * j + r) * 1024 + 256 * i + 4 * lane);
+                    else { const u32x2 v = *(const u32x2*)(hbuf + (size_t)(5 * j + r) * 1024 + 256 * i + 4 * lane); x[r][i] = (f32x4){bflo(v[0]), bfhi(v[0]), bflo(v[1]), bfhi(v[1])}; } }
             norm_rows<MODE, 5>(p, 5 * j, 1, x, gain, hbuf); }
     }
 }
-DI void dftgen_phase(LAS unsigned char* lds, CParams& p) {
+template <int MODE, int NR> DI void norm_range(CParams& p, int row_lo, int row_hi, int wv, int nwv) {
+    const int lane = TID() & 63;
+    const float* gsrc = p.in[MODE == 1 ? 12 : (MODE == 2 ? 22 : 26)];
+    f32x4 gain[4];
+#pragma unroll
+    for (int i = 0; i < 4; ++i) gain[i] = *(const f32x4*)(gsrc + 256 * i + 4 * lane);
+    bf16_t* hbuf = (bf16_t*)(p.ws + P_A);
+    for (int j = wv; j < (row_hi - row_lo) / NR; j += nwv) { f32x4 x[NR][4]; const int m0 = row_lo + NR * j;
+#pragma unroll
+        for (int r = 0; r < NR; ++r)
+#pragma unroll
+            for (int i = 0; i < 4; ++i) {
+                if (MODE == 3) x[r][i] = *(const f32x4*)(p.out + (size_t)(m0 + r) * 1024 + 256 * i + 4 * lane);
+                else { const u32x2 v = *(const u32x2*)(hbuf + (size_t)(m0 + r) * 1024 + 256 * i + 4 * lane); x[r][i] = (f32x4){bflo(v[0]), bfhi(v[0]), bflo(v[1]), bfhi(v[1])}; } }
+        norm_rows<MODE, NR>(p, m0, 1, x, gain, hbuf); }
+}
+DI void dftgen_phase(LAS unsigned char* lds, CParams& p, int first, int nblk) {
     LAS float* tab = (LAS float*)lds; const int tid = TID();
     __syncthreads();
     for (int i = tid; i < 4096; i += 512) tab[i] = cospif((float)i * (1.f / 2048.f));
     __syncthreads();
     bf16_t* C = (bf16_t*)(p.ws + P_DFTC); bf16_t* S = (bf16_t*)(p.ws + P_DFTS);
-    for (int i = BID() * 512 + tid; i < 4096 * 512; i += gridDim.x * 512) { const int k = i >> 9, t0 = (i & 511) * 8; float c[8], s[8];
+    for (int i = first * 512 + tid; i < 2048 * 256; i += nblk * 512) { const int k = i >> 8, t0 = (i & 255) * 8; float c[8], s[8];
 #pragma unroll
         for (int e = 0; e < 8; ++e) { const int m = (k * (t0 + e)) & 4095; c[e] = tab[m]; s[e] = tab[(m - 1024) & 4095]; }
         u32x4 oc, os;
 #pragma unroll
         for (int e = 0; e < 4; ++e) { oc[e] = pk2(c[2 * e], c[2 * e + 1]); os[e] = pk2(s[2 * e], s[2 * e + 1]); }
-        *(u32x4*)(C + (size_t)k * 4096 + t0) = oc; *(u32x4*)(S + (size_t)k * 4096 + t0) = os; }
+        *(u32x4*)(C + (size_t)k * 2048 + t0) = oc; *(u32x4*)(S + (size_t)k * 2048 + t0) = os; }
     bf16_t* C2 = (bf16_t*)(p.ws + OFF_C256); bf16_t* S2 = (bf16_t*)(p.ws + OFF_S256);
-    for (int i = BID() * 512 + tid; i < 256 * 32; i += gridDim.x * 512) { const int k = i >> 5, t0 = (i & 31) * 8; float c[8], s[8];
+    for (int i = first * 512 + tid; i < 256 * 32; i += nblk * 512) { const int k = i >> 5, t0 = (i & 31) * 8; float c[8], s[8];
 #pragma unroll
         for (int e = 0; e < 8; ++e) { const int m = ((k * (t0 + e)) & 255) * 16; c[e] = tab[m]; s[e] = tab[(m - 1024) & 4095]; }
         u32x4 oc, os;
 #pragma unroll
         for (int e = 0; e < 4; ++e) { oc[e] = pk2(c[2 * e], c[2 * e + 1]); os[e] = pk2(s[2 * e], s[2 * e + 1]); }
-        *(u32x4*)(C2 + (size_t)k * 4096 + t0) = oc; *(u32x4*)(S2 + (size_t)k * 4096 + t0) = os; }
+        *(u32x4*)(C2 + (size_t)k * 2048 + t0) = oc; *(u32x4*)(S2 + (size_t)k * 2048 + t0) = os; }
+}
+DI void fold_phase(LAS unsigned char* lds, CParams& p) {
+    bf16_t* gT = (bf16_t*)(p.ws + P_GT); bf16_t* fm = (bf16_t*)(p.ws + P_FM); LAS float* red = (LAS float*)lds; const int tid = TID();
+    for (int i = BID() * 512 + tid; i < 4096 * 256; i += gridDim.x * 512) {
+        const int rb = i >> 8, j = i & 255; const int row = rb >> 2, b = rb & 3; const int t0 = 8 * j;
+        bf16_t* base = gT + (size_t)row * MT + MCTX + b * 4096;
+        const u32x4 own = *(const u32x4*)(base + t0), mir = *(const u32x4*)(base + 4096 - t0 - 8);
+        const float m1 = (j > 0) ? bf2f(base[4096 - t0]) : 0.f; const float sg = row < 512 ? 1.f : -1.f;
+        float o[8], mv[8];
+#pragma unroll
+        for (int e = 0; e < 4; ++e) { o[2 * e] = bflo(own[e]); o[2 * e + 1] = bfhi(own[e]); mv[2 * e] = bflo(mir[e]); mv[2 * e + 1] = bfhi(mir[e]); }
+        o[0] += sg * m1;
+#pragma unroll
+        for (int e = 1; e < 8; ++e) o[e] += sg * mv[8 - e];
+        u32x4 r; r[0] = pk2(o[0], o[1]); r[1] = pk2(o[2], o[3]); r[2] = pk2(o[4], o[5]); r[3] = pk2(o[6], o[7]);
+        *(u32x4*)(base + t0) = r;
+        float alt = bflo(r[0]) - bfhi(r[0]) + bflo(r[1]) - bfhi(r[1]) + bflo(r[2]) - bfhi(r[2]) + bflo(r[3]) - bfhi(r[3]);
+#pragma unroll
+        for (int of = 32; of >= 1; of >>= 1) alt += __shfl_xor(alt, of);
+        __syncthreads();
+        if ((tid & 63) == 0) red[tid >> 6] = alt;
+        __syncthreads();
+        if ((tid & 255) == 0 && row < 512) { const int w0 = tid >> 6; const float tot = red[w0] + red[w0 + 1] + red[w0 + 2] + red[w0 + 3] + bf2f(base[2048]);
+            fm[(size_t)(MCTX + b * 4096 + 2048) * 512 + row] = (bf16_t)(pk2(tot * 0.001381067932004975f, 0.f) & 0xffffu); }
+    }
 }
 constexpr int HTB = 128 * 64 * 2;
 DI int lds_byte(int r, int c) { const int st = (r >> 4) * 2 + (c >> 5), rr = r & 15, cc = c & 31, ob = rr * 64 + cc * 2; return st * 1024 + (ob ^ (((ob >> 9) & 1) << 5)); }
@@ -233,14 +280,15 @@
 enum { K_UP = 0, K_RES = 1, K_SW = 2, K_IN2 = 3, K_PL = 4, K_DFT = 5, K_PROJ = 6, K_RESD = 7 };
 template <int KIND> struct KLd { static constexpr int A = 1024, B = 1024; };
 template <> struct KLd<K_RESD> { static constexpr int A = DFF, B = DFF; };
-template <> struct KLd<K_DFT> { static constexpr int A = 4096, B = MT; };
+template <> struct KLd<K_DFT> { static constexpr int A = 2048, B = MT; };
 template <> struct KLd<K_PROJ> { static constexpr int A = 0, B = 1536; };
-struct GP { const bf16_t* A; const bf16_t* B; int K; int gtoff; float scale; };
+struct GP { const bf16_t* A; const bf16_t* B; int K; int gtoff; float scale; int u0, ustep, ubase, ulim; };
+DI void gp_default(GP& g) { g.u0 = BID(); g.ustep = gridDim.x; g.ubase = 0; g.ulim = 0x7fffffff; }
 
 template <int KIND> DI bool get_unit(CParams& p, const GP& g, int L, UD& u) {
     u.nseg = 1; u.ty = 0; u.A[1] = nullptr; u.B[1] = nullptr; u.lda[1] = 0; u.ldb[1] = 0; u.nt[1] = 0;
     if (KIND == K_UP) { if (L >= 80 * 22) return false; tile_map(L, 80, 22, u.pm, u.pn); u.A[0] = (const char*)(g.A + (size_t)u.pm * 256 * 1024); u.B[0] = (const char*)(g.B + (size_t)u.pn * 256 * 1024); u.lda[0] = u.ldb[0] = 1024; u.nt[0] = 16; return true; }
-    if (KIND == K_RES || KIND == K_RESD) { if (L >= 80 * 4) return false; tile_map(L, 80, 4, u.pm, u.pn); u.A[0] = (const char*)(g.A + (size_t)u.pm * 256 * g.K); u.B[0] = (const char*)(g.B + (size_t)u.pn * 256 * g.K); u.lda[0] = u.ldb[0] = g.K; u.nt[0] = g.K / 64; return true; }
+    if (KIND == K_RES || KIND == K_RESD) { if (L >= 80 * 4) return false; if (L < 256) tile_map(L, 64, 4, u.pm, u.pn); else { u.pm = 64 + ((L - 256) >> 2); u.pn = (L - 256) & 3; } u.A[0] = (const char*)(g.A + (size_t)u.pm * 256 * g.K); u.B[0] = (const char*)(g.B + (size_t)u.pn * 256 * g.K); u.lda[0] = u.ldb[0] = g.K; u.nt[0] = g.K / 64; return true; }
     if (KIND == K_SW) { if (L >= 5 * 80) return false; if (L < 320) tile_map(L, 4, 80, u.pm, u.pn); else { u.pm = 4; u.pn = L - 320; }
         u.A[0] = (u.pm < 4) ? (const char*)((const bf16_t*)(p.ws + OFF_WINS) + (size_t)u.pm * 256 * 1024) : (const char*)((const bf16_t*)(p.ws + OFF_WINN) + (size_t)12 * 256 * 1024); u.B[0] = (const char*)((const bf16_t*)(p.ws + P_A) + (size_t)u.pn * 256 * 1024); u.lda[0] = u.ldb[0] = 1024; u.nt[0] = 16; return true; }
     if (KIND == K_IN2) { if (L >= 640 + 320) return false; u.lda[0] = u.ldb[0] = 1024; u.nt[0] = 16; const bf16_t* h2 = (const bf16_t*)(p.ws + P_A);
@@ -248,12 +296,12 @@
         else { tile_map(L - 640, 80, 4, u.pm, u.pn); u.ty = 1; u.A[0] = (const char*)(h2 + (size_t)u.pm * 256 * 1024); u.B[0] = (const char*)((const bf16_t*)(p.ws + OFF_WINN) + (size_t)u.pn * 256 * 1024); }
         return true; }
     if (KIND == K_PL) { if (L >= 80 * 8) return false; tile_map(L, 80, 8, u.pm, u.pn); u.A[0] = (const char*)((const bf16_t*)(p.ws + P_A) + (size_t)u.pm * 256 * 1024); u.B[0] = (const char*)((const bf16_t*)(p.ws + OFF_WINN) + (size_t)(4 + u.pn) * 256 * 1024); u.lda[0] = u.ldb[0] = 1024; u.nt[0] = 16; return true; }
-    if (KIND == K_DFT) { if (L >= 160) return false; u.nseg = 2; const bf16_t* gT = (const bf16_t*)(p.ws + P_GT);
-        if (L < 128) { const int b = L >> 5, r = L & 31; u.pm = r >> 1; u.pn = r & 1; u.ty = b;
-            u.A[0] = (const char*)((const bf16_t*)(p.ws + P_DFTC) + (size_t)u.pm * 256 * 4096); u.A[1] = (const char*)((const bf16_t*)(p.ws + P_DFTS) + (size_t)u.pm * 256 * 4096); u.lda[0] = u.lda[1] = 4096;
-            u.B[0] = (const char*)(gT + (size_t)(u.pn * 256) * MT + MCTX + b * 4096); u.B[1] = (const char*)(gT + (size_t)(512 + u.pn * 256) * MT + MCTX + b * 4096); u.ldb[0] = u.ldb[1] = MT; u.nt[0] = u.nt[1] = 64; }
-        else { const int j = L - 128; const int b = j >> 1; u.pm = 0; u.pn = j & 1; u.ty = 4 + b;
-            u.A[0] = (const char*)(p.ws + OFF_C256); u.A[1] = (const char*)(p.ws + OFF_S256); u.lda[0] = u.lda[1] = 4096;
+    if (KIND == K_DFT) { if (L >= 96) return false; u.nseg = 2; const bf16_t* gT = (const bf16_t*)(p.ws + P_GT);
+        if (L < 64) { const int b = L >> 4, r = L & 15; u.pm = r >> 1; u.pn = r & 1; u.ty = b;
+            u.A[0] = (const char*)((const bf16_t*)(p.ws + P_DFTC) + (size_t)u.pm * 256 * 2048); u.A[1] = (const char*)((const bf16_t*)(p.ws + P_DFTS) + (size_t)u.pm * 256 * 2048); u.lda[0] = u.lda[1] = 2048;
+            u.B[0] = (const char*)(gT + (size_t)(u.pn * 256) * MT + MCTX + b * 4096); u.B[1] = (const char*)(gT + (size_t)(512 + u.pn * 256) * MT + MCTX + b * 4096); u.ldb[0] = u.ldb[1] = MT; u.nt[0] = u.nt[1] = 32; }
+        else { const int j = L - 64; const int b = j >> 1; u.pm = 0; u.pn = j & 1; u.ty = 4 + b;
+            u.A[0] = (const char*)(p.ws + OFF_C256); u.A[1] = (const char*)(p.ws + OFF_S256); u.lda[0] = u.lda[1] = 2048;
             u.B[0] = (const char*)(gT + (size_t)(u.pn * 256) * MT + b * 256); u.B[1] = (const char*)(gT + (size_t)(512 + u.pn * 256) * MT + b * 256); u.ldb[0] = u.ldb[1] = MT; u.nt[0] = u.nt[1] = 4; }
         return true; }
     if (KIND == K_PROJ) { if (L >= 80 * 4) return false; tile_map(L, 80, 4, u.pm, u.pn); u.nseg = 2;
@@ -261,22 +309,41 @@
         u.A[1] = (const char*)((const bf16_t*)(p.ws + P_R) + (size_t)u.pm * 256 * 1024); u.B[1] = (const char*)((const bf16_t*)(p.ws + OFF_WPF) + (size_t)u.pn * 256 * 1536 + 512); u.lda[1] = 1024; u.ldb[1] = 1536; u.nt[1] = 16; return true; }
     return false;
 }
+DI void st16_wt(const void* base, unsigned voff, u32x4 v) { asm volatile("global_store_dwordx4 %0, %1, %2 sc1\n\ts_nop 1" :: "v"(voff), "v"(v), "s"(base) : "memory"); }
 DI u32x4 pack8(const f32x4& a, const f32x4& b) { u32x4 o; o[0] = pk2(a[0], a[1]); o[1] = pk2(a[2], a[3]); o[2] = pk2(b[0], b[1]); o[3] = pk2(b[2], b[3]); return o; }
 template <int KIND> DI void gemm_mid(CParams& p, f32x4 (&acc)[2][2][4][2], const UD& u, int wr, int wc, int fr, int fq) {
+    if (KIND == K_DFT) {
+        const bool lat = u.ty < 4; const float keep = lat ? 0.f : 1.f;
+        char* st = (char*)(p.ws + P_STASH) + (size_t)(u.ty * 16 + u.pm * 2 + u.pn) * 262144; const unsigned lo = (unsigned)TID() * 16u;
+#pragma unroll
+        for (int ai = 0; ai < 2; ++ai)
+#pragma unroll
+            for (int bj = 0; bj < 2; ++bj)
+#pragma unroll
+                for (int m = 0; m < 4; ++m)
+#pragma unroll
+                    for (int n = 0; n < 2; ++n) { if (lat) *(f32x4*)(st + opq(lo) + (unsigned)((((ai * 2 + bj) * 4 + m) * 2 + n) * 8192)) = acc[ai][bj][m][n]; acc[ai][bj][m][n] *= keep; }
+    }
     if (KIND == K_PROJ) {
         const char* zg = (const char*)(p.ws + P_ZG);
         const unsigned o0 = (unsigned)(((u.pm * 256 + wr * 64 + fr) * 2048 + u.pn * 256 + wc * 32 + 8 * fq) * 2);
 #pragma unroll
         for (int ai = 0; ai < 2; ++ai)
 #pragma unroll
-            for (int m = 0; m < 4; ++m) {
-#pragma unroll
-                for (int bj = 0; bj < 2; ++bj) { const unsigned o = opq(o0 + (unsigned)(((ai * 128 + m * 16) * 2048 + bj * 128) * 2));
-                    const u32x4 ga = *(const u32x4*)(zg + o), gb = *(const u32x4*)(zg + o + 2048);
-#pragma unroll
-                    for (int e = 0; e < 4; ++e) { const float a0 = bflo(ga[e]), a1 = bfhi(ga[e]), b0 = bflo(gb[e]), b1 = bfhi(gb[e]);
-                        acc[ai][bj][m][e >> 1][(e & 1) * 2] *= (1.f + __expf(-b0)) * __builtin_amdgcn_rcpf(1.f + __expf(-a0)); acc[ai][bj][m][e >> 1][(e & 1) * 2 + 1] *= (1.f + __expf(-b1)) * __builtin_amdgcn_rcpf(1.f + __expf(-a1)); }
-                    asm volatile("" : "+v"(acc[ai][bj][m][0]), "+v"(acc[ai][bj][m][1]) :: "memory"); } }
+            for (int mp = 0; mp < 2; ++mp) { u32x4 ga[2][2], gb[2][2];
+#pragma unroll
+                for (int mm = 0; mm < 2; ++mm)
+#pragma unroll
+                    for (int bj = 0; bj < 2; ++bj) { const unsigned o = opq(o0 + (unsigned)(((ai * 128 + (2 * mp + mm) * 16) * 2048 + bj * 128) * 2)); ga[mm][bj] = *(const u32x4*)(zg + o); gb[mm][bj] = *(const u32x4*)(zg + o + 2048); }
+#pragma unroll
+                for (int mm = 0; mm < 2; ++mm) { const int m = 2 * mp + mm;
+#pragma unroll
+                    for (int bj = 0; bj < 2; ++bj) {
+#pragma unroll
+                        for (int e = 0; e < 4; ++e) { const float a0 = bflo(ga[mm][bj][e]), a1 = bfhi(ga[mm][bj][e]), b0 = bflo(gb[mm][bj][e]), b1 = bfhi(gb[mm][bj][e]);
+                            acc[ai][bj][m][e >> 1][(e & 1) * 2] *= (1.f + __expf(-b0)) * __builtin_amdgcn_rcpf(1.f + __expf(-a0)); acc[ai][bj][m][e >> 1][(e & 1) * 2 + 1] *= (1.f + __expf(-b1)) * __builtin_amdgcn_rcpf(1.f + __expf(-a1)); }
+                        asm volatile("" : "+v"(acc[ai][bj][m][0]), "+v"(acc[ai][bj][m][1])); } }
+                asm volatile("" ::: "memory"); }
     }
 }
 template <int KIND> DI void gemm_epi(CParams& p, const GP& g, f32x4 (&acc)[2][2][4][2], const UD& u, int wr, int wc, int fr, int fq) {
@@ -289,17 +356,21 @@
             for (int m = 0; m < 4; ++m) { f32x4 a, b;
 #pragma unroll
                 for (int e = 0; e < 4; ++e) { a[e] = siluf_(acc[ai][0][m][0][e]) * acc[ai][1][m][0][e]; b[e] = siluf_(acc[ai][0][m][1][e]) * acc[ai][1][m][1][e]; }
-                *(u32x4*)(act + (size_t)(r0 + ai * 128 + m * 16) * DFF + u.pn * 128 + wc * 32 + 8 * fq) = pack8(a, b); }
+                st16_wt(act, (unsigned)(((r0 + ai * 128 + m * 16) * DFF + u.pn * 128 + wc * 32 + 8 * fq) * 2), pack8(a, b)); }
     } else if (KIND == K_RES || KIND == K_RESD) {
         const float* gt = (const float*)(p.ws + OFF_MOD) + (u.pm < 16 ? 4 : ((u.pm - 16) >> 4)) * 9216 + g.gtoff;
-#pragma unroll
-        for (int bj = 0; bj < 2; ++bj)
-#pragma unroll
-            for (int n = 0; n < 2; ++n) { const int col = c0 + bj * 128 + 4 * n; const f32x4 gv = *(const f32x4*)(gt + col) * g.scale;
-#pragma unroll
-                for (int ai = 0; ai < 2; ++ai)
-#pragma unroll
-                    for (int m = 0; m < 4; ++m) { float* xp = p.out + (size_t)(r0 + ai * 128 + m * 16) * 1024 + col; f32x4 xv = *(const f32x4*)xp; xv += gv * acc[ai][bj][m][n]; *(f32x4*)xp = xv; } }
+        bf16_t* xb = (bf16_t*)(p.ws + P_A);
+        const float scl = fabsf(g.scale); const bool wb = g.scale > 0.f;
+#pragma unroll
+        for (int bj = 0; bj < 2; ++bj) { const int col = c0 + bj * 128; const f32x4 gv0 = *(const f32x4*)(gt + col) * scl, gv1 = *(const f32x4*)(gt + col + 4) * scl;
+#pragma unroll
+            for (int ai = 0; ai < 2; ++ai) { f32x4 xv[4][2];
+#pragma unroll
+                for (int m = 0; m < 4; ++m) { const float* xp = p.out + (size_t)(r0 + ai * 128 + m * 16) * 1024 + col; xv[m][0] = *(const f32x4*)xp; xv[m][1] = *(const f32x4*)(xp + 4); }
+#pragma unroll
+                for (int m = 0; m < 4; ++m) { const size_t ro = (size_t)(r0 + ai * 128 + m * 16) * 1024 + col; float* xp = p.out + ro;
+                    const f32x4 x0 = xv[m][0] + gv0 * acc[ai][bj][m][0], x1 = xv[m][1] + gv1 * acc[ai][bj][m][1];
+                    *(f32x4*)xp = x0; *(f32x4*)(xp + 4) = x1; if (wb) *(u32x4*)(xb + ro) = pack8(x0, x1); } } }
     } else if (KIND == K_SW && u.pm == 4) {
         if (wr == 0) { float* alrT = (float*)(p.ws + P_ALR);
 #pragma unroll
@@ -316,7 +387,7 @@
 #pragma unroll
             for (int m = 0; m < 4; ++m)
 #pragma unroll
-                for (int bj = 0; bj < 2; ++bj) *(u32x4*)(dst + (size_t)(r0 + ai * 128 + m * 16) * MT + c0 + bj * 128) = pack8(acc[ai][bj][m][0], acc[ai][bj][m][1]);
+                for (int bj = 0; bj < 2; ++bj) st16_wt(dst, (unsigned)(((r0 + ai * 128 + m * 16) * MT + c0 + bj * 128) * 2), pack8(acc[ai][bj][m][0], acc[ai][bj][m][1]));
     } else if (KIND == K_IN2) {
         { bf16_t* zr = (bf16_t*)(p.ws + P_R);
 #pragma unroll
@@ -324,7 +395,7 @@
 #pragma unroll
                 for (int m = 0; m < 4; ++m)
 #pragma unroll
-                    for (int bj = 0; bj < 2; ++bj) *(u32x4*)(zr + (size_t)(r0 + ai * 128 + m * 16) * 1024 + c0 + bj * 128) = pack8(acc[ai][bj][m][0], acc[ai][bj][m][1]);
+                    for (int bj = 0; bj < 2; ++bj) st16_wt(zr, (unsigned)(((r0 + ai * 128 + m * 16) * 1024 + c0 + bj * 128) * 2), pack8(acc[ai][bj][m][0], acc[ai][bj][m][1]));
         }
     } else if (KIND == K_PL) {
         bf16_t* zg = (bf16_t*)(p.ws + P_ZG);
@@ -333,30 +404,57 @@
 #pragma unroll
             for (int m = 0; m < 4; ++m)
 #pragma unroll
-                for (int bj = 0; bj < 2; ++bj) *(u32x4*)(zg + (size_t)(r0 + ai * 128 + m * 16) * 2048 + c0 + bj * 128) = pack8(acc[ai][bj][m][0], acc[ai][bj][m][1]);
+                for (int bj = 0; bj < 2; ++bj) st16_wt(zg, (unsigned)(((r0 + ai * 128 + m * 16) * 2048 + c0 + bj * 128) * 2), pack8(acc[ai][bj][m][0], acc[ai][bj][m][1]));
     } else if (KIND == K_DFT) {
-        bf16_t* fm = (bf16_t*)(p.ws + P_FM); const int tok0 = u.ty < 4 ? MCTX + u.ty * 4096 : (u.ty - 4) * 256; const float sc = u.ty < 4 ? 0.001381067932004975f : 0.005524271728019903f;
-#pragma unroll
-        for (int ai = 0; ai < 2; ++ai)
+        bf16_t* fm = (bf16_t*)(p.ws + P_FM); const bool lat = u.ty < 4; const int tok0 = lat ? MCTX + u.ty * 4096 : (u.ty - 4) * 256; const float sc = lat ? 0.001381067932004975f : 0.005524271728019903f;
+        f32x4 ny[2][2];
+#pragma unroll
+        for (int bj = 0; bj < 2; ++bj)
+#pragma unroll
+            for (int n = 0; n < 2; ++n)
+#pragma unroll
+                for (int e = 0; e < 4; ++e) { float v = 0.f;
+                    if (lat) { v = bf2f(((const bf16_t*)(p.ws + P_GT))[(size_t)(c0 + bj * 128 + 4 * n + e) * MT + tok0 + 2048]); v = (fr & 1) ? -v : v; }
+                    ny[bj][n][e] = v; }
+        if (!lat) {
+#pragma unroll
+            for (int ai = 0; ai < 2; ++ai)
+#pragma unroll
+                for (int m = 0; m < 4; ++m)
+#pragma unroll
+                    for (int bj = 0; bj < 2; ++bj) *(u32x4*)(fm + (size_t)(tok0 + r0 + ai * 128 + m * 16) * 512 + c0 + bj * 128) = pack8(acc[ai][bj][m][0] * sc, acc[ai][bj][m][1] * sc);
+        } else {
+            const char* st = (const char*)(p.ws + P_STASH) + (size_t)(u.ty * 16 + u.pm * 2 + u.pn) * 262144; const unsigned lo = (unsigned)TID() * 16u;
+#pragma unroll
+            for (int ai = 0; ai < 2; ++ai)
+#pragma unroll
+                for (int bj = 0; bj < 2; ++bj) { f32x4 pv[4][2];
+#pragma unroll
+                    for (int m = 0; m < 4; ++m) { const unsigned so = opq(lo) + (unsigned)((((ai * 2 + bj) * 4 + m) * 2) * 8192); pv[m][0] = *(const f32x4*)(st + so); pv[m][1] = *(const f32x4*)(st + so + 8192); }
+#pragma unroll
+                    for (int m = 0; m < 4; ++m) { const int k = r0 + ai * 128 + m * 16; const f32x4 p0 = pv[m][0] + ny[bj][0], p1 = pv[m][1] + ny[bj][1];
+                        *(u32x4*)(fm + (size_t)(tok0 + k) * 512 + c0 + bj * 128) = pack8((p0 + acc[ai][bj][m][0]) * sc, (p1 + acc[ai][bj][m][1]) * sc);
+                        if (k != 0) *(u32x4*)(fm + (size_t)(tok0 + 4096 - k) * 512 + c0 + bj * 128) = pack8((p0 - acc[ai][bj][m][0]) * sc, (p1 - acc[ai][bj][m][1]) * sc); }
+                    asm volatile("" ::: "memory"); }
+        }
+    } else if (KIND == K_PROJ) {
+        const char* zg = (const char*)(p.ws + P_ZG); char* mg = (char*)(p.ws + P_A1);
+        const unsigned o0 = (unsigned)((r0 * 2048 + c0) * 2), q0 = (unsigned)((r0 * 1024 + c0) * 2);
+#pragma unroll
+        for (int ai = 0; ai < 2; ++ai) { u32x4 gbv[4][2];
 #pragma unroll
             for (int m = 0; m < 4; ++m)
 #pragma unroll
-                for (int bj = 0; bj < 2; ++bj) *(u32x4*)(fm + (size_t)(tok0 + r0 + ai * 128 + m * 16) * 512 + c0 + bj * 128) = pack8(acc[ai][bj][m][0] * sc, acc[ai][bj][m][1] * sc);
-    } else if (KIND == K_PROJ) {
-        const char* zg = (const char*)(p.ws + P_ZG); char* mg = (char*)(p.ws + P_A);
-        const unsigned o0 = (unsigned)((r0 * 2048 + c0) * 2), q0 = (unsigned)((r0 * 1024 + c0) * 2);
-#pragma unroll
-        for (int ai = 0; ai < 2; ++ai)
-#pragma unroll
-            for (int m = 0; m < 4; ++m) {
-#pragma unroll
-                for (int bj = 0; bj < 2; ++bj) { const unsigned o = opq(o0 + (unsigned)(((ai * 128 + m * 16) * 2048 + bj * 128) * 2)), q = opq(q0 + (unsigned)(((ai * 128 + m * 16) * 1024 + bj * 128) * 2));
-                    const u32x4 gb = *(const u32x4*)(zg + o + 2048); f32x4 a, b;
+                for (int bj = 0; bj < 2; ++bj) gbv[m][bj] = *(const u32x4*)(zg + opq(o0 + (unsigned)(((ai * 128 + m * 16) * 2048 + bj * 128) * 2)) + 2048);
+#pragma unroll
+            for (int m = 0; m < 4; ++m)
+#pragma unroll
+                for (int bj = 0; bj < 2; ++bj) { const unsigned q = opq(q0 + (unsigned)(((ai * 128 + m * 16) * 1024 + bj * 128) * 2)); const u32x4 gb = gbv[m][bj]; f32x4 a, b;
 #pragma unroll
                     for (int e = 0; e < 2; ++e) { a[2 * e] = acc[ai][bj][m][0][2 * e] * __builtin_amdgcn_rcpf(1.f + __expf(-bflo(gb[e]))); a[2 * e + 1] = acc[ai][bj][m][0][2 * e + 1] * __builtin_amdgcn_rcpf(1.f + __expf(-bfhi(gb[e])));
                         b[2 * e] = acc[ai][bj][m][1][2 * e] * __builtin_amdgcn_rcpf(1.f + __expf(-bflo(gb[2 + e]))); b[2 * e + 1] = acc[ai][bj][m][1][2 * e + 1] * __builtin_amdgcn_rcpf(1.f + __expf(-bfhi(gb[2 + e]))); }
                     *(u32x4*)(mg + q) = pack8(a, b); }
-                asm volatile("" ::: "memory"); }
+            asm volatile("" ::: "memory"); }
     }
 }
 
@@ -382,9 +480,9 @@
 #define G_WAIT_L(n) asm volatile("s_waitcnt lgkmcnt(" #n ")" ::: "memory")
 #define G_BAR __builtin_amdgcn_s_barrier()
 #define G_SCHED __builtin_amdgcn_sched_barrier(0)
-    const int G = gridDim.x, cblk = BID();
+#define G_UNIT(i, ud) ((g.u0 + (i) * g.ustep < g.ulim) && get_unit<KIND>(p, g, g.ubase + g.u0 + (i) * g.ustep, ud))
     UD cu; int ui = 0;
-    if (!get_unit<KIND>(p, g, cblk, cu)) return;
+    if (!G_UNIT(0, cu)) return;
     f32x4 acc[2][2][4][2];
 #pragma unroll
     for (int a = 0; a < 2; ++a)
@@ -409,7 +507,7 @@
         for (int sg = 0; sg < NSEG; ++sg) {
             const char* nA; const char* nB; int nlda, nnt;
             if (sg + 1 < NSEG) { nA = cu.A[1]; nB = cu.B[1]; nlda = cu.lda[1]; nnt = cu.nt[1]; }
-            else { UD nu; has_next = get_unit<KIND>(p, g, (ui + 1) * G + cblk, nu);
+            else { UD nu; has_next = G_UNIT(ui + 1, nu);
                 if (has_next) { nA = nu.A[0]; nB = nu.B[0]; nlda = nu.lda[0]; nnt = nu.nt[0]; } else { nA = cA; nB = cB; nlda = clda; nnt = nt; } }
             if (LDA != 0) nlda = LDA;
             const size_t chA = (size_t)clda * 256;
@@ -448,7 +546,7 @@
                 for (int m = 0; m < 4; ++m)
 #pragma unroll
                     for (int n = 0; n < 2; ++n) acc[a][b][m][n] = (f32x4){0.f, 0.f, 0.f, 0.f};
-        ++ui; get_unit<KIND>(p, g, ui * G + cblk, cu);
+        ++ui; (void)G_UNIT(ui, cu);
     }
     G_WAIT_V(0);
     if (wr == 0) G_BAR;
@@ -463,7 +561,7 @@
     LAS bf16_t* qts = (LAS bf16_t*)(lds + 14336); LAS bf16_t* kts = (LAS bf16_t*)(lds + 49152); LAS bf16_t* khs = (LAS bf16_t*)(lds + 83968);
     const int tid = TID(), w = tid >> 6, lane = tid & 63, r32 = lane & 31, hh = lane >> 5, cg = tid >> 7, c = tid & 127;
     const bf16_t* qkvT = (const bf16_t*)(p.ws + P_QKV); const float* alr = (const float*)(p.ws + P_ALR); bf16_t* Ub = (bf16_t*)(p.ws + P_U); float* Dbuf = (float*)(p.ws + OFF_DBUF);
-    bf16_t* of = (bf16_t*)(p.ws + P_A); bf16_t* zr = (bf16_t*)(p.ws + P_R);
+    bf16_t* of = (bf16_t*)(p.ws + P_A1); bf16_t* zr = (bf16_t*)(p.ws + P_R);
     const int nitems = (MODE == 1) ? 256 : 320; constexpr int dir = DIR;
     for (int it = BID(); it < nitems; it += gridDim.x) {
         int h, b, isctx, m0, slot;
@@ -589,9 +687,12 @@
 #pragma unroll
                     for (int w2 = 0; w2 < 8; ++w2) tot += red[(par * 8 + w2) * 32 + r32];
                     const float rinv = rsqrtf(tot * (1.f / 256.f) + 1e-6f);
+                    u32x2 rrv[4];
+#pragma unroll
+                    for (int g4 = 0; g4 < 4; ++g4) rrv[g4] = *(const u32x2*)(rbase + ooff + 16 * g4);
 #pragma unroll
                     for (int g4 = 0; g4 < 4; ++g4) { const int dv0 = h * 256 + 32 * w + 8 * g4 + 4 * hh; const f32x4 gn = *(const f32x4*)(p.in[18] + dv0);
-                        char* rp = const_cast<char*>(rbase) + ooff + 16 * g4; const u32x2 rr = *(const u32x2*)rp;
+                        char* rp = const_cast<char*>(rbase) + ooff + 16 * g4; const u32x2 rr = rrv[g4];
                         u32x2 o2; o2[0] = pk2(ov[4 * g4] * rinv * gn[0] * siluf_(bflo(rr[0])), ov[4 * g4 + 1] * rinv * gn[1] * siluf_(bfhi(rr[0])));
                         o2[1] = pk2(ov[4 * g4 + 2] * rinv * gn[2] * siluf_(bflo(rr[1])), ov[4 * g4 + 3] * rinv * gn[3] * siluf_(bfhi(rr[1])));
                         *(u32x2*)rp = o2; }
@@ -712,26 +813,43 @@
         case 0: if (PH_ON(0)) prep_phase(lds, p); break;
         case 1: if (PH_ON(1)) modreduce_phase(p); break;
         case 2: if (PH_ON(2)) norm_phase<0>(p); break;
-        case 3: case 18: if (PH_ON(3)) { GP g{hA, (const bf16_t*)(p.ws + OFF_WUP), 1024, 0, 0.f}; gemm_phase<K_UP>(lds, p, g); } break;
-        case 4: case 19: if (PH_ON(4)) { GP g{(const bf16_t*)(p.ws + P_ACT), (const bf16_t*)(p.ws + OFF_WDN), DFF, ph == 4 ? 2048 : 8192, 0.5f}; gemm_phase<K_RESD>(lds, p, g); } break;
-        case 5: if (PH_ON(5)) { norm_phase<1>(p); dftgen_phase(lds, p); } break;
-        case 6: if (PH_ON(6)) { GP g{nullptr, nullptr, 1024, 0, 0.f}; gemm_phase<K_SW>(lds, p, g); } break;
-        case 7: if (PH_ON(7)) { GP g{nullptr, nullptr, 0, 0, 0.f}; gemm_phase<K_DFT>(lds, p, g);
-                  if (gridDim.x > 160) { if (BID() >= 160) conv_ffn((LAS float*)lds, p, 1, BID() - 160, gridDim.x - 160); } else conv_ffn((LAS float*)lds, p, 1, BID(), gridDim.x); } break;
-        case 8: if (PH_ON(8)) { GP g{nullptr, nullptr, 1024, 0, 0.f}; gemm_phase<K_IN2>(lds, p, g); } break;
+        case 3: case 18: if (PH_ON(3)) { GP g{hA, (const bf16_t*)(p.ws + OFF_WUP), 1024, 0, 0.f, 0, 0, 0, 0}; gp_default(g); gemm_phase<K_UP>(lds, p, g); } break;
+        case 4: case 19: if (PH_ON(4)) { GP g{(const bf16_t*)(p.ws + P_ACT), (const bf16_t*)(p.ws + OFF_WDN), DFF, ph == 4 ? 2048 : 8192, ph == 4 ? 0.5f : -0.5f, 0, 0, 0, 0}; gp_default(g); if (ph == 19) g.ulim = 256; gemm_phase<K_RESD>(lds, p, g);
+                  if (ph == 4) { if (gridDim.x > 64) { if (BID() >= 64) { prep_b(lds, p, BID() - 64, gridDim.x - 64); dftgen_phase(lds, p, BID() - 64, gridDim.x - 64); } } else { prep_b(lds, p, BID(), gridDim.x); dftgen_phase(lds, p, BID(), gridDim.x); } } } break;
+        case 5: if (PH_ON(5)) norm_phase<1>(p); break;
+        case 6: if (PH_ON(6)) { { GP g{nullptr, nullptr, 1024, 0, 0.f, 0, 0, 0, 0}; gp_default(g); gemm_phase<K_SW>(lds, p, g); }
+                  if (gridDim.x == 256) { GP g{nullptr, nullptr, 1024, 0, 0.f, 0, 0, 0, 0}; const int b = BID(); g.ubase = 0; g.u0 = b >= 144 ? b - 144 : 0; g.ustep = 112; g.ulim = b >= 144 ? 112 : 0; gemm_phase<K_IN2>(lds, p, g); } } break;
+        case 7: if (PH_ON(7)) {
+                  { GP g{nullptr, nullptr, 0, 0, 0.f, 0, 0, 0, 0}; gp_default(g); const int b = BID();
+                    if (gridDim.x == 256) { g.ubase = 0; g.ustep = 1; if (b < 64) { g.u0 = b; g.ulim = b + 1; } else if (b >= 96 && b < 128) { g.u0 = b - 32; g.ulim = b - 31; } else { g.u0 = 0; g.ulim = 0; } }
+                    gemm_phase<K_DFT>(lds, p, g); }
+                  { GP g{nullptr, nullptr, 1024, 0, 0.f, 0, 0, 0, 0}; const int nb = gridDim.x, b = BID();
+                    if (nb == 256) { if (b < 64) { g.ubase = 112; g.u0 = b; g.ustep = 64; g.ulim = 64; } else { g.ubase = 176; g.u0 = b - 64; g.ustep = 192; g.ulim = 784; } }
+                    else gp_default(g);
+                    gemm_phase<K_IN2>(lds, p, g); } } break;
         case 9: if (PH_ON(9)) { gla_phase<1, 0>(lds, p); gla_phase<1, 1>(lds, p); } break;
         case 10: if (PH_ON(10)) gla_pass2(p); break;
-        case 11: if (PH_ON(11)) gla_phase<2, 0>(lds, p); break;
-        case 12: if (PH_ON(12)) gla_phase<3, 1>(lds, p); break;
+        case 11: case 12: if (PH_ON(11)) { if (ph == 11) gla_phase<2, 0>(lds, p); else gla_phase<3, 1>(lds, p);
+                  GP g{nullptr, nullptr, 1024, 0, 0.f, 0, 0, 0, 0}; const int nb = gridDim.x, b = BID();
+                  if (nb > 64) { g.u0 = b >= 64 ? b - 64 : 0; g.ustep = nb - 64; g.ulim = b >= 64 ? 320 : 0; } else { g.u0 = b; g.ustep = nb; g.ulim = 320; }
+                  g.ubase = (ph == 11) ? 0 : 320; gemm_phase<K_PL>(lds, p, g); } break;
         case 13: if (PH_ON(13)) norm_phase<1>(p); break;
-        case 14: if (PH_ON(14)) { GP g{nullptr, nullptr, 1024, 0, 0.f}; gemm_phase<K_PL>(lds, p, g); } break;
-        case 15: if (PH_ON(15)) { GP g{nullptr, nullptr, 0, 0, 0.f}; gemm_phase<K_PROJ>(lds, p, g); } break;
-        case 16: if (PH_ON(16)) { GP g{hA, (const bf16_t*)(p.ws + OFF_WOUT), 1024, 5120, 1.f}; gemm_phase<K_RES>(lds, p, g); } break;
-        case 17: if (PH_ON(17)) norm_phase<2>(p); break;
-        case 20: if (PH_ON(20)) norm_phase<3>(p); break;
+        case 15: if (PH_ON(15)) { GP g{nullptr, nullptr, 0, 0, 0.f, 0, 0, 0, 0}; gp_default(g); gemm_phase<K_PROJ>(lds, p, g);
+                  if (gridDim.x > 64) { if (BID() >= 64) conv_ffn((LAS float*)lds, p, 1, BID() - 64, gridDim.x - 64); } else conv_ffn((LAS float*)lds, p, 1, BID(), gridDim.x); } break;
+        case 16: if (PH_ON(16)) { GP g{(const bf16_t*)(p.ws + P_A1), (const bf16_t*)(p.ws + OFF_WOUT), 1024, 5120, 1.f, 0, 0, 0, 0}; gp_default(g); g.ulim = 256; gemm_phase<K_RES>(lds, p, g); } break;
+        case 22: case 24: if (PH_ON(22)) {
+                  const int nb = gridDim.x, b = BID(); const bool solo = nb <= 64;
+                  if (b < 64 || solo) {
+                      if (ph == 22) { GP g{(const bf16_t*)(p.ws + P_A1), (const bf16_t*)(p.ws + OFF_WOUT), 1024, 5120, 1.f, 0, 0, 0, 0}; g.ubase = 256; g.u0 = b; g.ustep = solo ? nb : 64; g.ulim = 64; gemm_phase<K_RES>(lds, p, g); }
+                      else { GP g{(const bf16_t*)(p.ws + P_ACT), (const bf16_t*)(p.ws + OFF_WDN), DFF, 8192, -0.5f, 0, 0, 0, 0}; g.ubase = 256; g.u0 = b; g.ustep = solo ? nb : 64; g.ulim = 64; gemm_phase<K_RESD>(lds, p, g); } }
+                  if (b >= 64 || solo) { const int wv = (solo ? b : b - 64) * 8 + (TID() >> 6), nwv = (solo ? nb : nb - 64) * 8;
+                      if (ph == 22) norm_range<2, 4>(p, 0, 16384, wv, nwv); else norm_range<3, 4>(p, 0, 16384, wv, nwv); } } break;
+        case 23: if (PH_ON(23)) norm_range<2, 4>(p, 16384, MT, BID() * 8 + (TID() >> 6), gridDim.x * 8); break;
+        case 25: if (PH_ON(25)) norm_range<3, 4>(p, 16384, MT, BID() * 8 + (TID() >> 6), gridDim.x * 8); break;
+        case 21: if (PH_ON(21)) fold_phase(lds, p); break;
         default: break;
         }
-        if (si + 1 < nseq) { if (si == 0) grid.sync(); else xcd_barrier(xb); }
+        if (si + 1 < nseq) { if (nseq < 0) grid.sync(); else xcd_barrier(xb); }
     }
 }
 
@@ -753,12 +871,17 @@
 #ifndef PROBE_DUP
 #define PROBE_DUP
 #endif
+#ifndef PROBE_AMP
+#define PROBE_AMP 0u
+#endif
+    p.amp = PROBE_AMP;
     const int dup[] = {-1, PROBE_DUP};
     int n = 0;
-    for (int ph = 0; ph < NPHASE; ++ph) { p.seq[n++] = ph; for (unsigned k = 1; k < sizeof(dup) / sizeof(int); ++k) if (dup[k] == ph) p.seq[n++] = ph; }
+    const int order[NPHASE - 1] = {0, 2, 3, 4, 5, 6, 21, 7, 9, 10, 11, 12, 15, 16, 22, 23, 18, 19, 24, 25};
+    for (int oi = 0; oi < NPHASE - 1; ++oi) { const int ph = order[oi]; p.seq[n++] = ph; for (unsigned k = 1; k < sizeof(dup) / sizeof(int); ++k) if (dup[k] == ph) p.seq[n++] = ph; }
     if (hipMemsetAsync((unsigned char*)d_ws + OFF_BAR, 0, XCD_BAR_WORDS * 4, stream) != hipSuccess) { fprintf(stderr, "kernel_launch: memset of barrier words failed\n"); return; }
 #if MULTI_LAUNCH
-    for (int i = 0; i < n; ++i) { Params q = p; q.nseq = 1; q.seq[0] = p.seq[i]; for (int k = 1; k < 47; ++k) q.seq[k] = 0; hipLaunchKernelGGL(fwd_megakernel, dim3(grid_blocks), dim3(512), LDS_BYTES, stream, q); }
+    for (int i = 0; i < n; ++i) { Params q = p; q.nseq = 1; q.seq[0] = p.seq[i]; for (int k = 1; k < 46; ++k) q.seq[k] = 0; hipLaunchKernelGGL(fwd_megakernel, dim3(grid_blocks), dim3(512), LDS_BYTES, stream, q); }
 #else
     p.nseq = n;
     void* args[] = {&p};
```
